# Performance work log

Measured on AMD Instinct MI355X. Metric: run time of the kernel, lower is better.

Reference implementation:

```python
"""Hybrid diffusion / flow-matching backbone: DEPTH layers over latent tokens plus an un-noised context prefix.

Inputs:
  x      (BATCH, SEQ, D_MODEL)     latent tokens on a flattened grid (row = t // GRID_W, col = t % GRID_W)
  c      (BATCH, D_MODEL)          conditioning vector (timestep + pooled condition)
  ctx    (BATCH, CTX_LEN, D_MODEL) context tokens (no grid, no position)
  c_ctx  (D_MODEL,)                learned modulation vector for context tokens
  plus per-layer parameters.
Even layers: multi-head latent attention (A) and differential attention (B) as parallel head groups
(one combined input projection, concatenated heads, one output projection).
Odd layers: grouped-query attention with QK-norm and 2-D axial rotary (C).
Every layer: PEER product-key single-neuron expert FFN.
Each sub-layer: pre-RMSNorm, adaLN shift/scale, gated residual.
Output: latent stream (BATCH, SEQ, D_MODEL).
"""
import math
import jax, jax.numpy as jnp
from jax import lax
import numpy as np

D_MODEL = 2048
BATCH = 2
SEQ = 8192
DEPTH = 4

GRID_W = 64
CTX_LEN = 256
Q_BLOCK = 128
ROPE_BASE = 10000.0
EPS = 1e-6
N_EVEN = (DEPTH + 1) // 2
N_ODD = DEPTH // 2

A_HEADS = 8
A_Q_LORA = 768
A_KV_LORA = 512
A_NOPE = 128
A_ROPE = 64
A_V = 128
A_QK = A_NOPE + A_ROPE

B_HEADS = 8
B_DIM = 64
B_V = 2 * B_DIM

AB_SIZES = (A_Q_LORA, A_KV_LORA, A_ROPE, B_HEADS * 2 * B_DIM, B_HEADS * 2 * B_DIM, B_HEADS * B_V)
AB_IN = sum(AB_SIZES)
AB_OUT = A_HEADS * A_V + B_HEADS * B_V

C_HEADS = 16
C_KV_HEADS = 4
C_GROUP = C_HEADS // C_KV_HEADS
C_DIM = 128
C_IN = (C_HEADS + 2 * C_KV_HEADS) * C_DIM
C_OUT = C_HEADS * C_DIM

P_HEADS = 8
N_KEYS = 128
N_EXPERTS = N_KEYS * N_KEYS
P_DQ = 256
P_TOPK = 16
P_CHUNK = 128


def rmsnorm(x, g):
    xf = x.astype(jnp.float32)
    y = xf * lax.rsqrt(jnp.mean(xf * xf, axis=-1, keepdims=True) + EPS)
    return (y * g.astype(jnp.float32)).astype(x.dtype)


def modulate(h, shift, scale):
    return h * (1 + scale) + shift


def axial_angles(rows, rot_dim):
    n_freq = rot_dim // 4
    freqs = ROPE_BASE ** (-jnp.arange(n_freq, dtype=jnp.float32) / n_freq)
    row = jnp.broadcast_to(jnp.arange(rows, dtype=jnp.float32)[:, None], (rows, GRID_W)).reshape(-1)
    col = jnp.broadcast_to(jnp.arange(GRID_W, dtype=jnp.float32)[None, :], (rows, GRID_W)).reshape(-1)
    return row[:, None] * freqs, col[:, None] * freqs


def rope_half(x, ang):
    half = x.shape[-1] // 2
    a = ang.reshape((ang.shape[0],) + (1,) * (x.ndim - 3) + (ang.shape[-1],))
    cos = jnp.cos(a).astype(x.dtype)
    sin = jnp.sin(a).astype(x.dtype)
    x1, x2 = x[..., :half], x[..., half:]
    return jnp.concatenate([x1 * cos - x2 * sin, x1 * sin + x2 * cos], axis=-1)


def axial_rope(x, ang):
    row_ang, col_ang = ang
    half = x.shape[-1] // 2
    return jnp.concatenate([rope_half(x[..., :half], row_ang), rope_half(x[..., half:], col_ang)], axis=-1)


def sweep_query_blocks(fn, q):
    b, s = q.shape[:2]
    nb = s // Q_BLOCK
    blocks = jnp.moveaxis(q.reshape((b, nb, Q_BLOCK) + q.shape[2:]), 1, 0)
    out = lax.map(fn, blocks)
    return jnp.moveaxis(out, 0, 1).reshape((b, s) + out.shape[3:])


def attend(q, k, v, scale):
    s = jnp.einsum('bqhgd,bkhd->bhgqk', q, k).astype(jnp.float32) * scale
    p = jax.nn.softmax(s, axis=-1).astype(v.dtype)
    return jnp.einsum('bhgqk,bkhd->bqhgd', p, v)


def diff_attend(q, k, v, lam, scale):
    s = jnp.einsum('bqhmd,bkhmd->bhmqk', q, k).astype(jnp.float32) * scale
    p = jax.nn.softmax(s, axis=-1)
    w = (p[:, :, 0] - lam * p[:, :, 1]).astype(v.dtype)
    return jnp.einsum('bhqk,bkhd->bqhd', w, v)


def mixer_ab(h, hz, w_in, g_cq, w_uq, g_ckv, w_ukv, g_qn_a, g_kn_a, lam_vec, g_qn_b, g_kn_b, g_sub,
             w_out, ang_a, ang_b, lam_init, ctx_out):
    split_at = [int(i) for i in np.cumsum(AB_SIZES)[:-1]]

    def project(u):
        bsz, n = u.shape[:2]
        c_q, c_kv, k_rope, bq, bk, bv = jnp.split(u @ w_in, split_at, axis=-1)
        qa = rmsnorm((rmsnorm(c_q, g_cq) @ w_uq).reshape(bsz, n, A_HEADS, A_QK), g_qn_a)
        kv = (rmsnorm(c_kv, g_ckv) @ w_ukv).reshape(bsz, n, A_HEADS, A_NOPE + A_V)
        k_rope = jnp.broadcast_to(k_rope[:, :, None, :], (bsz, n, A_HEADS, A_ROPE))
        ka = rmsnorm(jnp.concatenate([kv[..., :A_NOPE], k_rope], axis=-1), g_kn_a)
        va = kv[..., A_NOPE:]
        qb = rmsnorm(bq.reshape(bsz, n, B_HEADS, 2, B_DIM), g_qn_b)
        kb = rmsnorm(bk.reshape(bsz, n, B_HEADS, 2, B_DIM), g_kn_b)
        vb = bv.reshape(bsz, n, B_HEADS, B_V)
        return qa, ka, va, qb, kb, vb

    def rope_mla(t):
        return jnp.concatenate([t[..., :A_NOPE], axial_rope(t[..., A_NOPE:], ang_a)], axis=-1)

    qa, ka, va, qb, kb, vb = project(h)
    qaz, kaz, vaz, qbz, kbz, vbz = project(hz)
    qa, ka = rope_mla(qa), rope_mla(ka)
    qb, kb = axial_rope(qb, ang_b), axial_rope(kb, ang_b)
    ka_all = jnp.concatenate([ka, kaz], axis=1)
    va_all = jnp.concatenate([va, vaz], axis=1)
    kb_all = jnp.concatenate([kb, kbz], axis=1)
    vb_all = jnp.concatenate([vb, vbz], axis=1)
    lv = lam_vec.astype(jnp.float32)
    lam = jnp.exp(jnp.sum(lv[0] * lv[1])) - jnp.exp(jnp.sum(lv[2] * lv[3])) + lam_init
    sa = A_QK ** -0.5
    sb = B_DIM ** -0.5

    def merge(oa, ob):
        bsz, n = oa.shape[:2]
        ob = rmsnorm(ob, g_sub) * (1.0 - lam_init)
        return jnp.concatenate([oa.reshape(bsz, n, -1), ob.reshape(bsz, n, -1)], axis=-1) @ w_out

    oa = sweep_query_blocks(lambda q: attend(q[:, :, :, None], ka_all, va_all, sa)[:, :, :, 0], qa)
    ob = sweep_query_blocks(lambda q: diff_attend(q, kb_all, vb_all, lam, sb), qb)
    out_x = merge(oa, ob)
    out_z = None
    if ctx_out:
        out_z = merge(attend(qaz[:, :, :, None], kaz, vaz, sa)[:, :, :, 0],
                      diff_attend(qbz, kbz, vbz, lam, sb))
    return out_x, out_z


def mixer_c(h, hz, w_in, g_qn, g_kn, w_out, ang, ctx_out):
    def project(u):
        bsz, n = u.shape[:2]
        p = u @ w_in
        q = p[..., :C_HEADS * C_DIM].reshape(bsz, n, C_KV_HEADS, C_GROUP, C_DIM)
        k = p[..., C_HEADS * C_DIM:(C_HEADS + C_KV_HEADS) * C_DIM].reshape(bsz, n, C_KV_HEADS, C_DIM)
        v = p[..., (C_HEADS + C_KV_HEADS) * C_DIM:].reshape(bsz, n, C_KV_HEADS, C_DIM)
        return rmsnorm(q, g_qn), rmsnorm(k, g_kn), v

    q, k, v = project(h)
    qz, kz, vz = project(hz)
    q, k = axial_rope(q, ang), axial_rope(k, ang)
    k_all = jnp.concatenate([k, kz], axis=1)
    v_all = jnp.concatenate([v, vz], axis=1)
    scale = C_DIM ** -0.5
    bsz, n = h.shape[:2]
    o = sweep_query_blocks(lambda qb: attend(qb, k_all, v_all, scale), q)
    out_x = o.reshape(bsz, n, C_OUT) @ w_out
    out_z = None
    if ctx_out:
        out_z = attend(qz, kz, vz, scale).reshape(bsz, hz.shape[1], C_OUT) @ w_out
    return out_x, out_z


def peer(h, w_pq, sub_keys, expert_u, expert_v):
    bsz, n, d = h.shape
    tokens = h.reshape(-1, P_CHUNK, d)

    def chunk(hc):
        q = (hc @ w_pq).reshape(P_CHUNK, P_HEADS, 2, P_DQ // 2)
        s = jnp.einsum('chpd,hpnd->chpn', q, sub_keys).astype(jnp.float32)
        s_top, i_top = lax.top_k(s, P_TOPK)
        cand = (s_top[:, :, 0, :, None] + s_top[:, :, 1, None, :]).reshape(P_CHUNK, P_HEADS, P_TOPK * P_TOPK)
        cand_idx = (i_top[:, :, 0, :, None] * N_KEYS + i_top[:, :, 1, None, :]).reshape(P_CHUNK, P_HEADS, P_TOPK * P_TOPK)
        best, pos = lax.top_k(cand, P_TOPK)
        idx = jnp.take_along_axis(cand_idx, pos, axis=-1)
        g = jax.nn.softmax(best, axis=-1)
        u = jnp.take(expert_u, idx, axis=0)
        a = jnp.einsum('cd,chkd->chk', hc, u).astype(jnp.float32)
        w = (g * jax.nn.gelu(a)).astype(h.dtype)
        vsel = jnp.take(expert_v, idx, axis=0)
        return jnp.einsum('chk,chkd->cd', w, vsel)

    return lax.map(chunk, tokens).reshape(bsz, n, d)


def setup_inputs(seed: int = 0) -> dict:
    key = jax.random.key(seed)
    ks = iter(jax.random.split(key, 40))
    f32 = jnp.float32

    def nrm(shape, scale):
        return jax.random.normal(next(ks), shape, f32) * scale

    def gain(shape):
        return 1.0 + 0.02 * jax.random.normal(next(ks), shape, f32)

    D = D_MODEL
    return {
        "x": nrm((BATCH, SEQ, D), 1.0),
        "c": nrm((BATCH, D), 1.0),
        "ctx": nrm((BATCH, CTX_LEN, D), 1.0),
        "c_ctx": nrm((D,), 1.0),
        "w_mod": nrm((DEPTH, D, 6 * D), 0.5 * D ** -0.5),
        "b_mod": nrm((DEPTH, 6 * D), 0.02),
        "g_norm1": gain((DEPTH, D)),
        "g_norm2": gain((DEPTH, D)),
        "w_in_ab": nrm((N_EVEN, D, AB_IN), D ** -0.5),
        "g_cq": gain((N_EVEN, A_Q_LORA)),
        "w_uq": nrm((N_EVEN, A_Q_LORA, A_HEADS * A_QK), A_Q_LORA ** -0.5),
        "g_ckv": gain((N_EVEN, A_KV_LORA)),
        "w_ukv": nrm((N_EVEN, A_KV_LORA, A_HEADS * (A_NOPE + A_V)), A_KV_LORA ** -0.5),
        "g_qn_a": gain((N_EVEN, A_QK)),
        "g_kn_a": gain((N_EVEN, A_QK)),
        "lam_vec": nrm((N_EVEN, 4, B_DIM), 0.1),
        "g_qn_b": gain((N_EVEN, B_DIM)),
        "g_kn_b": gain((N_EVEN, B_DIM)),
        "g_sub_b": gain((N_EVEN, B_V)),
        "w_out_ab": nrm((N_EVEN, AB_OUT, D), AB_OUT ** -0.5),
        "w_in_c": nrm((N_ODD, D, C_IN), D ** -0.5),
        "g_qn_c": gain((N_ODD, C_DIM)),
        "g_kn_c": gain((N_ODD, C_DIM)),
        "w_out_c": nrm((N_ODD, C_OUT, D), C_OUT ** -0.5),
        "w_pq": nrm((DEPTH, D, P_HEADS * P_DQ), D ** -0.5),
        "sub_keys": nrm((DEPTH, P_HEADS, 2, N_KEYS, P_DQ // 2), (P_DQ // 2) ** -0.5),
        "expert_u": nrm((DEPTH, N_EXPERTS, D), D ** -0.5),
        "expert_v": nrm((DEPTH, N_EXPERTS, D), (P_HEADS * P_TOPK) ** -0.5),
    }


def reference(x, c, ctx, c_ctx, w_mod, b_mod, g_norm1, g_norm2, w_in_ab, g_cq, w_uq, g_ckv, w_ukv,
              g_qn_a, g_kn_a, lam_vec, g_qn_b, g_kn_b, g_sub_b, w_out_ab, w_in_c, g_qn_c, g_kn_c,
              w_out_c, w_pq, sub_keys, expert_u, expert_v):
    seq = x.shape[1]
    rows = seq // GRID_W
    ang_a = axial_angles(rows, A_ROPE)
    ang_b = axial_angles(rows, B_DIM)
    ang_c = axial_angles(rows, C_DIM)
    z = ctx
    sc = jax.nn.silu(c)
    sz = jax.nn.silu(c_ctx)
    for layer in range(DEPTH):
        last = layer == DEPTH - 1
        e = layer // 2
        mod_x = (sc @ w_mod[layer] + b_mod[layer])[:, None, :]
        mod_z = sz @ w_mod[layer] + b_mod[layer]
        sh1, sc1, gt1, sh2, sc2, gt2 = jnp.split(mod_x, 6, axis=-1)
        zsh1, zsc1, zgt1, zsh2, zsc2, zgt2 = jnp.split(mod_z, 6, axis=-1)

        h = modulate(rmsnorm(x, g_norm1[layer]), sh1, sc1)
        hz = modulate(rmsnorm(z, g_norm1[layer]), zsh1, zsc1)
        if layer % 2 == 0:
            lam_init = 0.8 - 0.6 * math.exp(-0.3 * layer)
            out_x, out_z = mixer_ab(h, hz, w_in_ab[e], g_cq[e], w_uq[e], g_ckv[e], w_ukv[e],
                                    g_qn_a[e], g_kn_a[e], lam_vec[e], g_qn_b[e], g_kn_b[e],
                                    g_sub_b[e], w_out_ab[e], ang_a, ang_b, lam_init, not last)
        else:
            out_x, out_z = mixer_c(h, hz, w_in_c[e], g_qn_c[e], g_kn_c[e], w_out_c[e], ang_c, not last)
        x = x + gt1 * out_x
        x = x + gt2 * peer(modulate(rmsnorm(x, g_norm2[layer]), sh2, sc2),
                           w_pq[layer], sub_keys[layer], expert_u[layer], expert_v[layer])
        if not last:
            z = z + zgt1 * out_z
            z = z + zgt2 * peer(modulate(rmsnorm(z, g_norm2[layer]), zsh2, zsc2),
                                w_pq[layer], sub_keys[layer], expert_u[layer], expert_v[layer])
    return x
```

## Files before the change

### kernel.hip

```cpp
#include <hip/hip_runtime.h>
#include <stdint.h>
#include <stdio.h>

#ifndef MK_PER_PHASE_LAUNCH
#define MK_PER_PHASE_LAUNCH 0
#endif

#ifndef MLA_QL
#define MLA_QL 0
#endif
#ifndef GQA_QL
#define GQA_QL 0
#endif
#ifndef QKT_GRP
#define QKT_GRP 12
#endif
#ifndef EB
#define EB 4
#endif
#ifndef PV_PIPE
#define PV_PIPE 0
#endif
#ifndef ATT_DBL
#define ATT_DBL 0
#endif
#ifndef ATT_PRIO
#define ATT_PRIO 1
#endif
#ifndef MLA_SD
#define MLA_SD 1
#endif
#ifndef GQA_SD
#define GQA_SD 2
#endif
#ifndef ATT_SEL
#define ATT_SEL 3
#endif
#ifndef PH_DOUBLE
#define PH_DOUBLE 0u
#endif
#ifndef PH_MASK
#define PH_MASK 0xFFFFFFFFu
#endif
#define LAS __attribute__((address_space(3)))
typedef unsigned short bf16_t;
typedef short bf16x8 __attribute__((ext_vector_type(8)));
typedef short s16x4 __attribute__((ext_vector_type(4)));
typedef float f32x4 __attribute__((ext_vector_type(4)));
typedef float f32x2 __attribute__((ext_vector_type(2)));
typedef float f32x16 __attribute__((ext_vector_type(16)));
typedef unsigned u32x4 __attribute__((ext_vector_type(4)));
typedef unsigned u32x2 __attribute__((ext_vector_type(2)));
typedef __bf16 bf16x2_t __attribute__((ext_vector_type(2)));

constexpr int DM = 2048, NB = 2, SEQ = 8192, DEPTH = 4, CTXL = 256;
constexpr int TL = NB * SEQ;
constexpr int TZ = NB * CTXL;
constexpr int TT = TL + TZ;
constexpr int KPB = SEQ + CTXL;
constexpr int AB_IN = 4416, AB_INP = 4608;
constexpr int C_IN = 3072;
constexpr int NEXP = 16384;
constexpr float EPS = 1e-6f;
constexpr float LOG2E = 1.4426950408889634f;

constexpr size_t al256(size_t x) { return (x + 255) / 256 * 256; }
constexpr size_t WS_CTL = 0, CTL_BYTES = 1u << 20;
constexpr size_t WS_MOD = WS_CTL + CTL_BYTES;
constexpr size_t WS_TAB16 = WS_MOD + al256((size_t)4 * 3 * 12288 * 4);
constexpr size_t WS_TAB32 = WS_TAB16 + al256((size_t)128 * 16 * 2 * 4);
constexpr size_t WS_LAM = WS_TAB32 + al256((size_t)128 * 32 * 2 * 4);
constexpr size_t WS_WINAB = WS_LAM + 256;
constexpr size_t WS_WUQ = WS_WINAB + (size_t)2 * AB_INP * DM * 2;
constexpr size_t WS_WUKV = WS_WUQ + (size_t)2 * 1536 * 768 * 2;
constexpr size_t WS_WOUTAB = WS_WUKV + (size_t)2 * 2048 * 512 * 2;
constexpr size_t WS_WINC = WS_WOUTAB + (size_t)2 * DM * DM * 2;
constexpr size_t WS_WOUTC = WS_WINC + (size_t)2 * C_IN * DM * 2;
constexpr size_t WS_WPQ = WS_WOUTC + (size_t)2 * DM * DM * 2;
constexpr size_t WS_SUBK = WS_WPQ + (size_t)4 * DM * DM * 2;
constexpr size_t WS_EU = WS_SUBK + (size_t)4 * 8 * 2 * 128 * 128 * 2;
constexpr int EROW = DM * 6 / 8;
constexpr size_t WS_EV = WS_EU + (size_t)4 * NEXP * DM;
constexpr size_t WS_SU = WS_EV + (size_t)4 * NEXP * DM;
constexpr size_t WS_SV = WS_SU + (size_t)4 * NEXP * 4;
constexpr size_t WS_X = WS_SV + (size_t)4 * NEXP * 4;
constexpr size_t WS_H = WS_X + (size_t)TT * DM * 4;
constexpr size_t WS_P1 = WS_H + (size_t)TT * DM * 2;
constexpr size_t WS_QA = WS_P1 + (size_t)TT * AB_INP * 2;
constexpr size_t WS_KV = WS_QA + (size_t)TT * 1536 * 2;
constexpr size_t WS_Q1 = WS_KV + (size_t)TT * 2048 * 2;
constexpr size_t WS_K1 = WS_Q1 + (size_t)TT * 2048 * 2;
constexpr size_t WS_V1 = WS_K1 + (size_t)TT * 1536 * 2;
constexpr size_t WS_Q2 = WS_V1 + (size_t)TT * 1024 * 2;
constexpr size_t WS_K2 = WS_Q2 + (size_t)TT * 1024 * 2;
constexpr size_t WS_V2 = WS_K2 + (size_t)TT * 1024 * 2;
constexpr size_t WS_OF = WS_V2 + (size_t)TT * 1024 * 2;
constexpr size_t WS_AO = WS_OF + (size_t)TT * 3072 * 4;
constexpr size_t WS_PQ = WS_AO + (size_t)TT * DM * 2;
constexpr size_t WS_PIDX = WS_PQ + (size_t)TT * DM * 2;
constexpr size_t WS_PG = WS_PIDX + (size_t)TT * 128 * 4;
constexpr size_t WS_END = WS_PG + (size_t)TT * 128 * 4;

constexpr int LDS_MAIN = 157696;
constexpr int LDS_MISC = LDS_MAIN;
constexpr int LDS_BYTES = LDS_MAIN + 4096;

__device__ __forceinline__ unsigned cvt_pk_bf16(float lo, float hi) { unsigned r; asm("v_cvt_pk_bf16_f32 %0, %1, %2" : "=v"(r) : "v"(lo), "v"(hi)); return r; }
__device__ __forceinline__ float bf_lo(unsigned w) { return __uint_as_float(w << 16); }
__device__ __forceinline__ float bf_hi(unsigned w) { return __uint_as_float(w & 0xffff0000u); }
template <int M> __device__ __forceinline__ float swz_xor(float v) { return __int_as_float(__builtin_amdgcn_ds_swizzle(__float_as_int(v), (M << 10) | 0x1f)); }
__device__ __forceinline__ float xor32_partner(float v, int lane) {
    const auto rr = __builtin_amdgcn_permlane32_swap(__float_as_uint(v), __float_as_uint(v), false, false);
    return __uint_as_float(lane < 32 ? rr[1] : rr[0]);
}
__device__ __forceinline__ float hw_sum(float v) {
    v += swz_xor<16>(v); v += swz_xor<8>(v); v += swz_xor<4>(v); v += swz_xor<2>(v); v += swz_xor<1>(v);
    return v;
}
__device__ __forceinline__ float wave_sum(float v) {
    v = hw_sum(v);
    const auto rr = __builtin_amdgcn_permlane32_swap(__float_as_uint(v), __float_as_uint(v), false, false);
    return __uint_as_float(rr[0]) + __uint_as_float(rr[1]);
}
__device__ __forceinline__ float wave_max(float v) {
    v = fmaxf(v, swz_xor<16>(v)); v = fmaxf(v, swz_xor<8>(v)); v = fmaxf(v, swz_xor<4>(v)); v = fmaxf(v, swz_xor<2>(v)); v = fmaxf(v, swz_xor<1>(v));
    const auto rr = __builtin_amdgcn_permlane32_swap(__float_as_uint(v), __float_as_uint(v), false, false);
    return fmaxf(__uint_as_float(rr[0]), __uint_as_float(rr[1]));
}
__device__ __forceinline__ int mbcnt64(unsigned long long m) { return (int)__builtin_amdgcn_mbcnt_hi((unsigned)(m >> 32), __builtin_amdgcn_mbcnt_lo((unsigned)m, 0u)); }
__device__ __forceinline__ int fresh_lane() { int l; asm volatile("v_mbcnt_lo_u32_b32 %0, -1, 0\n\tv_mbcnt_hi_u32_b32 %0, -1, %0" : "=v"(l)); return l; }
__device__ __forceinline__ int krow_of(int t) { return t < TL ? (t >> 13) * KPB + (t & (SEQ - 1)) : ((t - TL) >> 8) * KPB + SEQ + ((t - TL) & (CTXL - 1)); }
__device__ __forceinline__ int vsel_of_row(int t) { return t < SEQ ? 0 : (t < TL ? 1 : 2); }

#define XB_TMO      128
#define XB_XCNT(j)  (256  + 64 * (j))
#define XB_XSUB(j)  (1280 + 64 * (j))
#define XB_XGEN(j)  (2304 + 64 * (j))
#define XB_TOP      3328
#define XB_TOPGEN   3392
#define XCD_BAR_WORDS 3456
#define XB_SPIN_CAP (1u << 27)
__device__ __forceinline__ unsigned xb_ld(unsigned* p)              { return __hip_atomic_load(p, __ATOMIC_RELAXED, __HIP_MEMORY_SCOPE_AGENT); }
__device__ __forceinline__ unsigned xb_add(unsigned* p, unsigned v) { return __hip_atomic_fetch_add(p, v, __ATOMIC_RELAXED, __HIP_MEMORY_SCOPE_AGENT); }
__device__ __forceinline__ unsigned xb_xcc_id() { return (unsigned)__builtin_amdgcn_s_getreg((3 << 11) | 20) & 0xFu; }
#define XB_SPIN(cond, bar) do { unsigned _sp = 0; while (cond) { __builtin_amdgcn_s_sleep(1); \
    if ((++_sp & 255u) == 0u) { if (xb_ld(&(bar)[XB_TMO])) break; if (_sp > XB_SPIN_CAP) { atomicAdd(&(bar)[XB_TMO], 1u); break; } } } } while (0)
struct XcdBarrier { unsigned* bar; unsigned x; volatile LAS unsigned* st; };
__device__ __forceinline__ XcdBarrier xcd_barrier_post(unsigned* bar, volatile LAS unsigned* st) {
    XcdBarrier b; b.bar = bar; b.x = xb_xcc_id(); b.st = st;
    if (threadIdx.x == 0) (void)xb_add(&bar[XB_XCNT(b.x)], 1u);
    return b;
}
__device__ __forceinline__ void xcd_barrier_complete(unsigned* bar, unsigned x, unsigned& nloc, unsigned& nx) {
    asm volatile("" : "+s"(x));
    const unsigned G = gridDim.x * gridDim.y * gridDim.z;
    unsigned sum, cnt, mine, sp = 0u;
    for (;;) {
        sum = 0u; cnt = 0u; mine = 0u;
#pragma unroll
        for (unsigned j = 0; j < 16; ++j) { const unsigned c = xb_ld(&bar[XB_XCNT(j)]); sum += c; cnt += (c > 0u) ? 1u : 0u; mine = (j == x) ? c : mine; }
        if (sum == G) break;
        __builtin_amdgcn_s_sleep(1);
        if ((++sp & 255u) == 0u) { if (xb_ld(&bar[XB_TMO])) break; if (sp > XB_SPIN_CAP) { atomicAdd(&bar[XB_TMO], 1u); break; } }
    }
    nloc = mine > 0u ? mine : 1u; nx = cnt > 0u ? cnt : 1u;
}
__device__ __forceinline__ void xcd_barrier(const XcdBarrier& b, const bool thread0  ) {
    asm volatile("s_waitcnt vmcnt(0)" ::: "memory");
    __syncthreads();
    if (thread0) {
        unsigned* bar = b.bar;
        __builtin_amdgcn_s_waitcnt(0);
        unsigned nloc = b.st[0], nx = b.st[1];
        if (nloc == 0u) { xcd_barrier_complete(bar, b.x, nloc, nx); b.st[0] = nloc; b.st[1] = nx; }
        const unsigned old = xb_add(&bar[XB_XSUB(b.x)], 1u);
        const unsigned gen = old / nloc;
        if (old + 1u == (gen + 1u) * nloc) {
            __builtin_amdgcn_fence(__ATOMIC_RELEASE, "agent");
            asm volatile("s_waitcnt vmcnt(0)" ::: "memory");
            const unsigned og = xb_add(&bar[XB_TOP], 1u);
            const unsigned tg = og / nx;
            if (og + 1u == (tg + 1u) * nx) xb_add(&bar[XB_TOPGEN], 1u);
            else XB_SPIN(xb_ld(&bar[XB_TOPGEN]) == tg, bar);
            __builtin_amdgcn_fence(__ATOMIC_ACQUIRE, "agent");
            xb_add(&bar[XB_XGEN(b.x)], 1u);
            asm volatile("s_waitcnt vmcnt(0)" ::: "memory");
        } else {
            XB_SPIN(xb_ld(&bar[XB_XGEN(b.x)]) == gen, bar);
            __builtin_amdgcn_fence(__ATOMIC_ACQUIRE, "agent");
            asm volatile("s_waitcnt vmcnt(0)" ::: "memory");
        }
    }
    __syncthreads();
}

namespace pg8 {
constexpr int BM = 256, BK = 64, HALF = 128, HTB = HALF * BK * 2, STAGE_BYTES = 8 * HTB, NXCD = 8, WGM = 8;
__host__ __device__ __forceinline__ int lds_byte(int r, int c) { const int st = (r >> 4) * 2 + (c >> 5), rr = r & 15, cc = c & 31, ob = rr * 64 + cc * 2; return st * 1024 + (ob ^ (((ob >> 9) & 1) << 5)); }
__host__ __device__ __forceinline__ void stage_rc(int b, int& R, int& C) { const int st = b / 1024, sb = b % 1024, swz = sb ^ (((sb >> 9) & 1) << 5); R = (st >> 1) * 16 + swz / 64; C = (st & 1) * 32 + (swz % 64) / 2; }
__host__ __device__ __forceinline__ int perm32(int rho) { const int n = rho >> 4, i = rho & 15; return 8 * (i >> 2) + 4 * n + (i & 3); }
struct Unit { int pm, pn; };
struct Gemm { const bf16_t* A; const bf16_t* Bt; int M, N, K, lda; };
struct StaticOrder {
    int nM, nN, nwg, G, c;
    __host__ __device__ void init(int M, int N, int G_, int c_) { nM = M / BM; nN = N / BM; nwg = nM * nN; G = G_; c = c_; }
    __host__ __device__ bool next(int i, Unit& u) const {
        const long L = (long)i * G + c; if (L >= nwg) return false;
        int wgid = (int)L; { const int q = nwg / NXCD, r = nwg % NXCD, xcd = wgid % NXCD, off = wgid / NXCD; wgid = (xcd < r ? xcd * (q + 1) : r * (q + 1) + (xcd - r) * q) + off; }
        const int nig = WGM * nN, gid = wgid / nig, fm = gid * WGM, gsz = (nM - fm) < WGM ? (nM - fm) : WGM;
        u.pm = fm + ((wgid % nig) % gsz); u.pn = (wgid % nig) / gsz; return true;
    }
    __device__ __forceinline__ void a_ready(const Unit&) const {}
    __device__ __forceinline__ void done(const Unit&) const {}
};
struct EpiBf16 {
    static constexpr bool PERM = true;
    bf16_t* O; int ldc;
    __device__ __forceinline__ void operator()(const f32x4 (&acc)[2][2][4][2], const Unit& u, int wr, int wc, int fr, int fq) const {
        const int row0 = u.pm * BM + wr * 64 + fr; const int col0 = u.pn * BM + wc * 32 + 8 * fq;
#pragma unroll
        for (int ai = 0; ai < 2; ++ai)
#pragma unroll
            for (int m = 0; m < 4; ++m) { bf16_t* rowp = O + (size_t)(row0 + ai * HALF + m * 16) * ldc + col0;
#pragma unroll
                for (int bj = 0; bj < 2; ++bj) { const f32x4 v0 = acc[ai][bj][m][0], v1 = acc[ai][bj][m][1];
                    u32x4 w; w.x = cvt_pk_bf16(v0[0], v0[1]); w.y = cvt_pk_bf16(v0[2], v0[3]); w.z = cvt_pk_bf16(v1[0], v1[1]); w.w = cvt_pk_bf16(v1[2], v1[3]);
                    *(u32x4*)(rowp + bj * HALF) = w; } }
    }
};
struct EpiResid {
    static constexpr bool PERM = false;
    float* X; const float* modl; int chunk;
    __device__ __forceinline__ void operator()(const f32x4 (&acc)[2][2][4][2], const Unit& u, int wr, int wc, int fr, int fq) const {
        const int row0 = u.pm * BM + wr * 64 + fr, col0 = u.pn * BM + wc * 32 + 4 * fq;
        const int vs = u.pm < 32 ? 0 : (u.pm < 64 ? 1 : 2);
        const float* gate = modl + (size_t)vs * 12288 + chunk * 2048 + col0;
        f32x4 gv[2][2];
#pragma unroll
        for (int bj = 0; bj < 2; ++bj)
#pragma unroll
            for (int n = 0; n < 2; ++n) gv[bj][n] = *(const f32x4*)(gate + bj * HALF + n * 16);
#pragma unroll
        for (int ai = 0; ai < 2; ++ai)
#pragma unroll
            for (int m = 0; m < 4; ++m) { float* rowp = X + (size_t)(row0 + ai * HALF + m * 16) * DM + col0;
#pragma unroll
                for (int bj = 0; bj < 2; ++bj)
#pragma unroll
                    for (int n = 0; n < 2; ++n) { float* p = rowp + bj * HALF + n * 16; const f32x4 xo = *(const f32x4*)p; *(f32x4*)p = xo + gv[bj][n] * acc[ai][bj][m][n]; } }
    }
};

template <class Epi, class Sched>
__device__ __forceinline__ void gemm_phase(LAS unsigned char* lds, const Gemm g, const Sched& S, const Epi& E, int tid_in) {
    const int tid_l = tid_in * 64 + fresh_lane();
    const int tid = tid_l, wid = tid_in  , lane = tid & 63, wr = wid >> 2, wc = wid & 3, fr = lane & 15, fq = lane >> 4;
    const int K = g.K, nt = K / BK, lda = g.lda;
    unsigned voffA[2], voffB[2];
#pragma unroll
    for (int i = 0; i < 2; ++i) { int R, C; stage_rc(tid * 16 + i * 8192, R, C); const int Rb = Epi::PERM ? ((R & ~31) + perm32(R & 31)) : R;
        voffA[i] = (unsigned)(R * lda + C) * 2u; voffB[i] = (unsigned)(Rb * K + C) * 2u; }
    const size_t kstep = (size_t)(BK * 2);
    const size_t hstepA = (size_t)HALF * lda * 2, hstepB = (size_t)HALF * K * 2;
    const size_t tstepA = 2 * hstepA, tstepB = 2 * hstepB;
    const unsigned ldsw = (unsigned)wid * 1024u;
    const int aoff = lds_byte(wr * 64 + fr, fq * 8), boff = lds_byte(wc * 32 + fr, fq * 8);
#define PG8_SA(b, h) (((b) * 2 + (h)) * HTB)
#define PG8_SB(b, h) ((4 + (b) * 2 + (h)) * HTB)
#define PG8_STAGE(bufoff, gbase, voff) do { _Pragma("unroll") for (int _i = 0; _i < 2; ++_i) \
        __builtin_amdgcn_global_load_lds((const unsigned*)((const char*)(gbase) + (voff)[_i]), (LAS unsigned*)(lds + (bufoff) + ldsw + _i * 8192), 16, 0, 0); } while (0)
#define PG8_LDA(dst, b, h) do { _Pragma("unroll") for (int m = 0; m < 4; ++m) _Pragma("unroll") for (int k = 0; k < 2; ++k) dst[m][k] = *(const LAS bf16x8*)(lds + PG8_SA(b, h) + aoff + m * 2048 + k * 1024); } while (0)
#define PG8_LDB(dst, b, h) do { _Pragma("unroll") for (int n = 0; n < 2; ++n) _Pragma("unroll") for (int k = 0; k < 2; ++k) dst[n][k] = *(const LAS bf16x8*)(lds + PG8_SB(b, h) + boff + n * 2048 + k * 1024); } while (0)
#define PG8_MMA(ai, bj, At, Bt) do { __builtin_amdgcn_s_setprio(1); _Pragma("unroll") for (int m = 0; m < 4; ++m) _Pragma("unroll") for (int n = 0; n < 2; ++n) _Pragma("unroll") for (int k = 0; k < 2; ++k) \
        acc[ai][bj][m][n] = __builtin_amdgcn_mfma_f32_16x16x32_bf16(Bt[n][k], At[m][k], acc[ai][bj][m][n], 0, 0, 0); __builtin_amdgcn_s_setprio(0); } while (0)
#define PG8_WAIT_V(n) asm volatile("s_waitcnt vmcnt(" #n ")" ::: "memory")
#define PG8_WAIT_L(n) asm volatile("s_waitcnt lgkmcnt(" #n ")" ::: "memory")
#define PG8_BAR __builtin_amdgcn_s_barrier()
#define PG8_SCHED __builtin_amdgcn_sched_barrier(0)
    Unit cur, nxt; int ui = 0;
    if (!S.next(0, cur)) return;
    f32x4 acc[2][2][4][2];
#pragma unroll
    for (int a = 0; a < 2; ++a)
#pragma unroll
        for (int b = 0; b < 2; ++b)
#pragma unroll
            for (int m = 0; m < 4; ++m)
#pragma unroll
                for (int n = 0; n < 2; ++n) acc[a][b][m][n] = (f32x4){0.f, 0.f, 0.f, 0.f};
    bf16x8 At[4][2], B0[2][2], B1[2][2];
    const char* cA = (const char*)g.A + (size_t)cur.pm * tstepA; const char* cB = (const char*)g.Bt + (size_t)cur.pn * tstepB;
    S.a_ready(cur);
    PG8_STAGE(PG8_SB(0, 0), cB, voffB); PG8_STAGE(PG8_SA(0, 0), cA, voffA); PG8_STAGE(PG8_SB(0, 1), cB + hstepB, voffB); PG8_STAGE(PG8_SA(0, 1), cA + hstepA, voffA);
    if (wr == 1) PG8_BAR;
    PG8_WAIT_V(4); PG8_BAR;
    PG8_STAGE(PG8_SB(1, 0), cB + kstep, voffB); PG8_STAGE(PG8_SA(1, 0), cA + kstep, voffA); PG8_STAGE(PG8_SB(1, 1), cB + hstepB + kstep, voffB);
    PG8_WAIT_V(6); PG8_BAR;
    for (;;) {
        const bool has_next = S.next(ui + 1, nxt);
        const char* nA = has_next ? (const char*)g.A + (size_t)nxt.pm * tstepA : cA; const char* nB = has_next ? (const char*)g.Bt + (size_t)nxt.pn * tstepB : cB;
        for (int t = 0; t < nt; t += 2) {
            const bool last = (t == nt - 2);
            const char* a1 = cA + (size_t)(t + 1) * kstep;
            const char* a2 = last ? nA : cA + (size_t)(t + 2) * kstep; const char* b2 = last ? nB : cB + (size_t)(t + 2) * kstep;
            const char* a3 = a2 + kstep; const char* b3 = b2 + kstep;
            if (last && has_next) S.a_ready(nxt);
            PG8_LDB(B0, 0, 0); PG8_SCHED; PG8_LDA(At, 0, 0); PG8_STAGE(PG8_SA(1, 1), a1 + hstepA, voffA);
            PG8_WAIT_L(8); PG8_BAR; PG8_WAIT_L(0); PG8_MMA(0, 0, At, B0); PG8_BAR; PG8_SCHED;
            PG8_LDB(B1, 0, 1); PG8_STAGE(PG8_SB(0, 0), b2, voffB);
            PG8_BAR; PG8_WAIT_L(0); PG8_MMA(0, 1, At, B1); PG8_BAR;
            PG8_LDA(At, 0, 1); PG8_STAGE(PG8_SA(0, 0), a2, voffA);
            PG8_BAR; PG8_WAIT_L(0); PG8_MMA(1, 0, At, B0); PG8_BAR; PG8_SCHED;
            PG8_STAGE(PG8_SB(0, 1), b2 + hstepB, voffB);
            PG8_WAIT_V(6); PG8_BAR; PG8_MMA(1, 1, At, B1); PG8_BAR;
            PG8_LDB(B0, 1, 0); PG8_SCHED; PG8_LDA(At, 1, 0); PG8_STAGE(PG8_SA(0, 1), a2 + hstepA, voffA);
            PG8_WAIT_L(8); PG8_BAR; PG8_WAIT_L(0); PG8_MMA(0, 0, At, B0); PG8_BAR; PG8_SCHED;
            PG8_LDB(B1, 1, 1); PG8_STAGE(PG8_SB(1, 0), b3, voffB);
            PG8_BAR; PG8_WAIT_L(0); PG8_MMA(0, 1, At, B1); PG8_BAR;
            PG8_LDA(At, 1, 1); PG8_STAGE(PG8_SA(1, 0), a3, voffA);
            PG8_BAR; PG8_WAIT_L(0); PG8_MMA(1, 0, At, B0); PG8_BAR; PG8_SCHED;
            PG8_STAGE(PG8_SB(1, 1), b3 + hstepB, voffB);
            PG8_WAIT_V(6); PG8_BAR; PG8_MMA(1, 1, At, B1); PG8_BAR;
        }
        E(acc, cur, wr, wc, fr, fq); S.done(cur);
        if (!has_next) break;
#pragma unroll
        for (int a = 0; a < 2; ++a)
#pragma unroll
            for (int b = 0; b < 2; ++b)
#pragma unroll
                for (int m = 0; m < 4; ++m)
#pragma unroll
                    for (int n = 0; n < 2; ++n) acc[a][b][m][n] = (f32x4){0.f, 0.f, 0.f, 0.f};
        cur = nxt; cA = nA; cB = nB; ++ui;
    }
    PG8_WAIT_V(0);
    if (wr == 0) PG8_BAR;
    PG8_BAR;
#undef PG8_SA
#undef PG8_SB
#undef PG8_STAGE
#undef PG8_LDA
#undef PG8_LDB
#undef PG8_MMA
#undef PG8_WAIT_V
#undef PG8_WAIT_L
#undef PG8_BAR
#undef PG8_SCHED
}
}

namespace att {
constexpr int NW = 8, QBLK = 32, KVBLK = 64, DV = 128;
constexpr float THR = 8.f;
constexpr int SHM_V = KVBLK * DV * 2;
#define SBAR() __builtin_amdgcn_sched_barrier(0)
__device__ __forceinline__ int crow(int r, int hi) { return (r & 3) + 8 * (r >> 2) + 4 * hi; }
__device__ __forceinline__ unsigned cvtpk(float lo, float hi) { unsigned r; asm volatile("v_cvt_pk_bf16_f32 %0, %1, %2" : "=v"(r) : "v"(lo), "v"(hi)); return r; }
__device__ __forceinline__ void partialSM(f32x16& p0, f32x16& p1, float& m_reg, float& mn, float& alpha, const float C, const float thr_raw) {
    float pmax = p0[0];
#pragma unroll
    for (int r = 1; r < 16; ++r) pmax = fmaxf(pmax, p0[r]);
#pragma unroll
    for (int r = 0; r < 16; ++r) pmax = fmaxf(pmax, p1[r]);
    { auto rr = __builtin_amdgcn_permlane32_swap(__float_as_uint(pmax), __float_as_uint(pmax), false, false);
      pmax = fmaxf(__uint_as_float(rr[0]), __uint_as_float(rr[1])); }
    if (__builtin_expect(__all(pmax - m_reg <= thr_raw), 1)) { mn = m_reg; alpha = 1.f; }
    else { mn = fmaxf(m_reg, pmax); alpha = __builtin_amdgcn_exp2f((m_reg - mn) * C); m_reg = mn; }
    const float mnC = -mn * C;
#pragma unroll
    for (int r = 0; r < 16; ++r) p0[r] = fmaf(p0[r], C, mnC);
#pragma unroll
    for (int r = 0; r < 16; ++r) p1[r] = fmaf(p1[r], C, mnC);
#pragma unroll
    for (int r = 0; r < 16; ++r) p0[r] = __builtin_amdgcn_exp2f(p0[r]);
}
__device__ __forceinline__ void finishSM(f32x16& p0, f32x16& p1, float alpha, float& l_reg, bf16x8& pa0, bf16x8& pa1, bf16x8& pa2, bf16x8& pa3) {
#pragma unroll
    for (int r = 0; r < 16; ++r) p1[r] = __builtin_amdgcn_exp2f(p1[r]);
    float ps = 0;
#pragma unroll
    for (int r = 0; r < 16; ++r) ps += p0[r];
#pragma unroll
    for (int r = 0; r < 16; ++r) ps += p1[r];
    { auto rr = __builtin_amdgcn_permlane32_swap(__float_as_uint(ps), __float_as_uint(ps), false, false);
      ps = __uint_as_float(rr[0]) + __uint_as_float(rr[1]); }
    l_reg = l_reg * alpha + ps;
#define PK4(P, BASE, OUT) do { unsigned a0 = cvtpk(P[BASE + 0], P[BASE + 1]), a1 = cvtpk(P[BASE + 2], P[BASE + 3]);   \
    unsigned b0 = cvtpk(P[BASE + 4], P[BASE + 5]), b1 = cvtpk(P[BASE + 6], P[BASE + 7]);                              \
    auto r0 = __builtin_amdgcn_permlane32_swap(a0, b0, false, false); auto r1 = __builtin_amdgcn_permlane32_swap(a1, b1, false, false); \
    u32x4 w = {r0[0], r1[0], r0[1], r1[1]}; OUT = *reinterpret_cast<bf16x8*>(&w); } while (0)
    PK4(p0, 0, pa0); PK4(p0, 8, pa1); PK4(p1, 0, pa2); PK4(p1, 8, pa3);
#undef PK4
}
__device__ __forceinline__ void partialSM_nm(f32x16& p0) {
#pragma unroll
    for (int r = 0; r < 16; ++r) p0[r] = __builtin_amdgcn_exp2f(p0[r]);
}
template <int DQK, int QL>
__device__ __forceinline__ void qkt(f32x16& p0, f32x16& p1, const char* Ks, const bf16x8 (&qr)[DQK / 16 - QL], const char* qpark, int r32, int hi) {
    constexpr int RS = DQK * 2 + 16, NQR = DQK / 16 - QL, GRP = (DQK > 128) ? QKT_GRP : DQK / 16;
    p0 = f32x16{}; p1 = f32x16{};
#pragma unroll
    for (int g0 = 0; g0 < DQK / 16; g0 += GRP) {
#pragma unroll
        for (int d0 = g0; d0 < g0 + GRP; ++d0) { const int cb = (d0 * 16 + hi * 8) * 2;
            const bf16x8 b0 = *reinterpret_cast<const bf16x8*>(Ks + r32 * RS + cb);
            const bf16x8 b1 = *reinterpret_cast<const bf16x8*>(Ks + (32 + r32) * RS + cb);
            bf16x8 qf; if (d0 < NQR) qf = qr[d0 < NQR ? d0 : 0]; else qf = *reinterpret_cast<const bf16x8*>(qpark + (d0 - NQR) * 1024);
            p0 = __builtin_amdgcn_mfma_f32_32x32x16_bf16(b0, qf, p0, 0, 0, 0);
            p1 = __builtin_amdgcn_mfma_f32_32x32x16_bf16(b1, qf, p1, 0, 0, 0); }
        if (g0 + GRP < DQK / 16) SBAR();
    }
}
__device__ __forceinline__ int v_st(int k, int c) { const int kk = (k & ~0xC) | ((k & 4) << 1) | ((k & 8) >> 1); return ((kk >> 3) * 4 + (c >> 5)) * 512 + ((kk & 7) * 32 + (c & 31)) * 2; }
__device__ __forceinline__ int v_rd_base(int lane) { return ((lane & 3) << 3) | (((lane >> 2) & 3) << 6) | (((lane >> 4) & 1) << 5) | (((lane >> 5) & 1) << 8); }
constexpr int v_rd_off(int d0, int ks, int half) { return d0 * 512 + ks * 4096 + half * 2048; }
template <int OFF> __device__ __forceinline__ s16x4 tr_read(int vb) {
    s16x4 r; asm volatile("ds_read_b64_tr_b16 %0, %1 offset:%2" : "=&v"(r) : "v"(vb), "i"(OFF) : "memory"); return r;
}
template <int D0> __device__ __forceinline__ void pv_one(f32x16& od, int vb, bf16x8 pa0, bf16x8 pa1, bf16x8 pa2, bf16x8 pa3) {
    const s16x4 l0 = tr_read<v_rd_off(D0, 0, 0)>(vb), h0 = tr_read<v_rd_off(D0, 0, 1)>(vb), l1 = tr_read<v_rd_off(D0, 1, 0)>(vb), h1 = tr_read<v_rd_off(D0, 1, 1)>(vb);
    const s16x4 l2 = tr_read<v_rd_off(D0, 2, 0)>(vb), h2 = tr_read<v_rd_off(D0, 2, 1)>(vb), l3 = tr_read<v_rd_off(D0, 3, 0)>(vb), h3 = tr_read<v_rd_off(D0, 3, 1)>(vb);
    asm volatile("s_waitcnt lgkmcnt(0)" ::: "memory"); SBAR();
#define PK(L, H) (bf16x8){L[0], L[1], L[2], L[3], H[0], H[1], H[2], H[3]}
    od = __builtin_amdgcn_mfma_f32_32x32x16_bf16(pa0, PK(l0, h0), od, 0, 0, 0);
    od = __builtin_amdgcn_mfma_f32_32x32x16_bf16(pa1, PK(l1, h1), od, 0, 0, 0);
    od = __builtin_amdgcn_mfma_f32_32x32x16_bf16(pa2, PK(l2, h2), od, 0, 0, 0);
    od = __builtin_amdgcn_mfma_f32_32x32x16_bf16(pa3, PK(l3, h3), od, 0, 0, 0);
#undef PK
}
__device__ __forceinline__ void pv_d0(f32x16* o, int vb, bf16x8 pa0, bf16x8 pa1, bf16x8 pa2, bf16x8 pa3) {
    pv_one<0>(o[0], vb, pa0, pa1, pa2, pa3); pv_one<1>(o[1], vb, pa0, pa1, pa2, pa3); pv_one<2>(o[2], vb, pa0, pa1, pa2, pa3); pv_one<3>(o[3], vb, pa0, pa1, pa2, pa3);
}
struct VFrag { s16x4 l0, h0, l1, h1, l2, h2, l3, h3; };
template <int D0> __device__ __forceinline__ void pv_rd(VFrag& f, int vb) {
    f.l0 = tr_read<v_rd_off(D0, 0, 0)>(vb); f.h0 = tr_read<v_rd_off(D0, 0, 1)>(vb); f.l1 = tr_read<v_rd_off(D0, 1, 0)>(vb); f.h1 = tr_read<v_rd_off(D0, 1, 1)>(vb);
    f.l2 = tr_read<v_rd_off(D0, 2, 0)>(vb); f.h2 = tr_read<v_rd_off(D0, 2, 1)>(vb); f.l3 = tr_read<v_rd_off(D0, 3, 0)>(vb); f.h3 = tr_read<v_rd_off(D0, 3, 1)>(vb);
}
__device__ __forceinline__ void pv_mm(f32x16& od, const VFrag& f, bf16x8 pa0, bf16x8 pa1, bf16x8 pa2, bf16x8 pa3) {
#define PK(L, H) (bf16x8){L[0], L[1], L[2], L[3], H[0], H[1], H[2], H[3]}
    od = __builtin_amdgcn_mfma_f32_32x32x16_bf16(pa0, PK(f.l0, f.h0), od, 0, 0, 0);
    od = __builtin_amdgcn_mfma_f32_32x32x16_bf16(pa1, PK(f.l1, f.h1), od, 0, 0, 0);
    od = __builtin_amdgcn_mfma_f32_32x32x16_bf16(pa2, PK(f.l2, f.h2), od, 0, 0, 0);
    od = __builtin_amdgcn_mfma_f32_32x32x16_bf16(pa3, PK(f.l3, f.h3), od, 0, 0, 0);
#undef PK
}
__device__ __forceinline__ void pv_d0_pipe(f32x16* o, int vb, bf16x8 pa0, bf16x8 pa1, bf16x8 pa2, bf16x8 pa3) {
    VFrag fa, fb;
    pv_rd<0>(fa, vb); pv_rd<1>(fb, vb);
    asm volatile("s_waitcnt lgkmcnt(8)" ::: "memory"); SBAR(); pv_mm(o[0], fa, pa0, pa1, pa2, pa3); SBAR();
    pv_rd<2>(fa, vb);
    asm volatile("s_waitcnt lgkmcnt(8)" ::: "memory"); SBAR(); pv_mm(o[1], fb, pa0, pa1, pa2, pa3); SBAR();
    pv_rd<3>(fb, vb);
    asm volatile("s_waitcnt lgkmcnt(8)" ::: "memory"); SBAR(); pv_mm(o[2], fa, pa0, pa1, pa2, pa3); SBAR();
    asm volatile("s_waitcnt lgkmcnt(0)" ::: "memory"); SBAR(); pv_mm(o[3], fb, pa0, pa1, pa2, pa3);
}
template <int DQK> struct ScaleOf { static constexpr float scale = DQK == 192 ? 0.07216878364870322f : (DQK == 128 ? 0.08838834764831845f : 0.125f); };
template <int DQK, int SDEPTH, int QL, bool NOMAX, int ldq, int ldk, int ldv, int ldo>
__device__ __forceinline__ void attn_body(const bf16_t* __restrict__ Qb, const bf16_t* __restrict__ Kh, const bf16_t* __restrict__ Vh,
                                          bf16_t* __restrict__ Ob, int seq, char* lds, int tid_in, const float negMC) {
    constexpr float C = 1.0f, thr_raw = THR * 1.4426950408889634f;
    constexpr int RS = DQK * 2 + 16  , SHM_K = KVBLK * RS, NKP = DQK / 64, KPR = DQK / 8;
    const int tid_l = tid_in * 64 + fresh_lane();
    const int tid = tid_l, wid = tid_in  , lane = tid & 63, r32 = lane & 31, hi = lane >> 5;
    char* V_lds = lds; char* K_lds = lds + 2 * SHM_V;
    float* ws = (float*)(lds + 2 * SHM_V + 2 * SHM_K) + wid * 64; float* li_l = ws; float* al_l = ws + 32;
    constexpr int NQR = DQK / 16 - QL;
    char* qpark = lds + 2 * SHM_V + 2 * SHM_K + 2048 + wid * (QL * 1024) + lane * 16;
    float m_reg = -1e30f, l_reg = 0; f32x16 o[4] = {}; bf16x8 qr[NQR];
    const bf16_t* Qw = Qb + (size_t)(wid * QBLK + r32) * ldq + hi * 8;
#pragma unroll
    for (int d0 = 0; d0 < NQR; ++d0) qr[d0] = *reinterpret_cast<const bf16x8*>(Qw + d0 * 16);
#pragma unroll
    for (int d0 = 0; d0 < QL; ++d0) *(bf16x8*)(qpark + d0 * 1024) = *reinterpret_cast<const bf16x8*>(Qw + (NQR + d0) * 16);
    const int sr = tid >> 4, sc = (tid & 15) * 8, vst0 = v_st(sr, sc), vst1 = v_st(32 + sr, sc);
    int koff[NKP], klds[NKP];
#pragma unroll
    for (int i = 0; i < NKP; ++i) { const int row = tid >> 3, c8 = (tid & 7) + 8 * i; koff[i] = row * ldk + c8 * 8; klds[i] = row * RS + c8 * 16; }
    const int vb0 = (int)(uintptr_t)V_lds + v_rd_base(lane);
    bf16x8 sv0[SDEPTH], sv1[SDEPTH], sk[SDEPTH][NKP];
#define SLOAD(i, k0) do { sv0[i] = *reinterpret_cast<const bf16x8*>(&Vh[(size_t)((k0) + sr) * ldv + sc]); sv1[i] = *reinterpret_cast<const bf16x8*>(&Vh[(size_t)((k0) + 32 + sr) * ldv + sc]); \
    _Pragma("unroll") for (int _q = 0; _q < NKP; ++_q) sk[i][_q] = *reinterpret_cast<const bf16x8*>(&Kh[(size_t)(k0) * ldk + koff[_q]]); } while (0)
#define SWRITE(b, i) do { *(bf16x8*)(V_lds + (b) * SHM_V + vst0) = sv0[i]; *(bf16x8*)(V_lds + (b) * SHM_V + vst1) = sv1[i]; \
    _Pragma("unroll") for (int _q = 0; _q < NKP; ++_q) *(bf16x8*)(K_lds + (b) * SHM_K + klds[_q]) = sk[i][_q]; } while (0)
#define SWAIT() do { if constexpr (SDEPTH == 2) { if constexpr (NKP == 1) asm volatile("s_waitcnt vmcnt(3)" ::: "memory"); else if constexpr (NKP == 2) asm volatile("s_waitcnt vmcnt(4)" ::: "memory"); else asm volatile("s_waitcnt vmcnt(5)" ::: "memory"); } \
    else asm volatile("s_waitcnt vmcnt(0)" ::: "memory"); } while (0)
#define PVD0(...) do { if constexpr (PV_PIPE != 0) pv_d0_pipe(__VA_ARGS__); else pv_d0(__VA_ARGS__); } while (0)
#define RESC(a) do { if constexpr (!NOMAX) if (__any((a) < 1.f)) { if (hi == 0) al_l[r32] = (a); asm volatile("s_waitcnt lgkmcnt(0)" ::: "memory"); \
    _Pragma("unroll") for (int d = 0; d < 4; ++d) _Pragma("unroll") for (int r = 0; r < 16; ++r) o[d][r] *= al_l[crow(r, hi)]; } } while (0)
    f32x16 pA0, pA1, pB0, pB1; float mnA, mnB, alA, alB; bf16x8 pa0, pa1, pa2, pa3; const int NT = seq / KVBLK;
    if (ATT_PRIO && wid >= 4) __builtin_amdgcn_s_setprio(1);
    constexpr int SE = 0, SO = SDEPTH - 1;
    SLOAD(SE, 0); asm volatile("s_waitcnt vmcnt(0)" ::: "memory"); SWRITE(0, SE); __syncthreads();
    qkt<DQK, QL>(pA0, pA1, K_lds, qr, qpark, r32, hi); if constexpr (NOMAX) { partialSM_nm(pA0); alA = 1.f; } else partialSM(pA0, pA1, m_reg, mnA, alA, C, thr_raw);
    SLOAD(SO, KVBLK); if constexpr (SDEPTH == 2) { if (2 < NT) SLOAD(SE, 2 * KVBLK); }
    SWAIT(); SWRITE(1, SO); __syncthreads();
    for (int j = 1; j + 1 < NT; j += 2) {
        SBAR(); qkt<DQK, QL>(pB0, pB1, K_lds + SHM_K, qr, qpark, r32, hi);
        finishSM(pA0, pA1, alA, l_reg, pa0, pa1, pa2, pa3); SBAR();
        SLOAD(SO, (j + SDEPTH) * KVBLK); SBAR();
        PVD0(o, vb0, pa0, pa1, pa2, pa3); if constexpr (NOMAX) { partialSM_nm(pB0); alB = 1.f; } else partialSM(pB0, pB1, m_reg, mnB, alB, C, thr_raw);
        __syncthreads(); SWAIT(); SWRITE(0, SE);
        RESC(alB); __syncthreads();
        SBAR(); qkt<DQK, QL>(pA0, pA1, K_lds, qr, qpark, r32, hi);
        finishSM(pB0, pB1, alB, l_reg, pa0, pa1, pa2, pa3); SBAR();
        if (SDEPTH == 1 || j + 3 < NT) SLOAD(SE, (j + 1 + SDEPTH) * KVBLK); SBAR();
        PVD0(o, vb0 + SHM_V, pa0, pa1, pa2, pa3); if constexpr (NOMAX) { partialSM_nm(pA0); alA = 1.f; } else partialSM(pA0, pA1, m_reg, mnA, alA, C, thr_raw);
        __syncthreads(); SWAIT(); SWRITE(1, SO);
        RESC(alA); __syncthreads();
    }
    SBAR(); qkt<DQK, QL>(pB0, pB1, K_lds + SHM_K, qr, qpark, r32, hi);
    finishSM(pA0, pA1, alA, l_reg, pa0, pa1, pa2, pa3); SBAR();
    PVD0(o, vb0, pa0, pa1, pa2, pa3); if constexpr (NOMAX) { partialSM_nm(pB0); alB = 1.f; } else partialSM(pB0, pB1, m_reg, mnB, alB, C, thr_raw);
    __syncthreads(); RESC(alB);
    finishSM(pB0, pB1, alB, l_reg, pa0, pa1, pa2, pa3); SBAR();
    PVD0(o, vb0 + SHM_V, pa0, pa1, pa2, pa3);
    if (ATT_PRIO) __builtin_amdgcn_s_setprio(0);
    if (hi == 0) li_l[r32] = l_reg; asm volatile("s_waitcnt lgkmcnt(0)" ::: "memory");
    float rli[16];
#pragma unroll
    for (int r = 0; r < 16; ++r) rli[r] = __builtin_amdgcn_rcpf(li_l[crow(r, hi)]);
    bf16_t* Ow = Ob + (size_t)(wid * QBLK) * ldo + (r32 & ~1);
    const bool odd = (r32 & 1) != 0;
#pragma unroll
    for (int r = 0; r < 16; r += 2) { const int orow = crow(r, hi) + (odd ? 1 : 0);
#pragma unroll
        for (int d0 = 0; d0 < 4; ++d0) { const float a = o[d0][r] * rli[r], b = o[d0][r + 1] * rli[r + 1];
            const float recv = swz_xor<1>(odd ? a : b);
            const unsigned w = odd ? cvtpk(recv, b) : cvtpk(a, recv);
            *(unsigned*)(Ow + (size_t)orow * ldo + d0 * 32) = w; } }
    __syncthreads();
#undef SLOAD
#undef SWRITE
#undef SWAIT
#undef RESC
#undef PVD0
}
template <int DQK, int QL, int ldq, int ldk, int ldv, int ldo>
__device__ __forceinline__ void attn_body_simple(const bf16_t* __restrict__ Qb, const bf16_t* __restrict__ Kh, const bf16_t* __restrict__ Vh,
                                                 bf16_t* __restrict__ Ob, int seq, char* lds, int tid_in) {
    constexpr float C = 1.0f, thr_raw = THR * 1.4426950408889634f;
    constexpr int RS = DQK * 2 + 16  , SHM_K = KVBLK * RS, NKP = DQK / 64, KPR = DQK / 8;
    const int tid_l = tid_in * 64 + fresh_lane();
    const int tid = tid_l, wid = tid_in  , lane = tid & 63, r32 = lane & 31, hi = lane >> 5;
    char* V_lds = lds; char* K_lds = lds + 2 * SHM_V;
    float* ws = (float*)(lds + 2 * SHM_V + 2 * SHM_K) + wid * 64; float* li_l = ws; float* al_l = ws + 32;
    constexpr int NQR = DQK / 16 - QL;
    char* qpark = lds + 2 * SHM_V + 2 * SHM_K + 2048 + wid * (QL * 1024) + lane * 16;
    float m_reg = -1e30f, l_reg = 0; f32x16 o[4] = {}; bf16x8 qr[NQR];
    const bf16_t* Qw = Qb + (size_t)(wid * QBLK + r32) * ldq + hi * 8;
#pragma unroll
    for (int d0 = 0; d0 < NQR; ++d0) qr[d0] = *reinterpret_cast<const bf16x8*>(Qw + d0 * 16);
#pragma unroll
    for (int d0 = 0; d0 < QL; ++d0) *(bf16x8*)(qpark + d0 * 1024) = *reinterpret_cast<const bf16x8*>(Qw + (NQR + d0) * 16);
    const int sr = tid >> 4, sc = (tid & 15) * 8, vst0 = v_st(sr, sc), vst1 = v_st(32 + sr, sc);
    int koff[NKP], klds[NKP];
#pragma unroll
    for (int i = 0; i < NKP; ++i) { const int row = tid >> 3, c8 = (tid & 7) + 8 * i; koff[i] = row * ldk + c8 * 8; klds[i] = row * RS + c8 * 16; }
    const int vb0 = (int)(uintptr_t)V_lds + v_rd_base(lane);
    bf16x8 sv0, sv1, sk[NKP];
#define SLOAD(k0) do { sv0 = *reinterpret_cast<const bf16x8*>(&Vh[(size_t)((k0) + sr) * ldv + sc]); sv1 = *reinterpret_cast<const bf16x8*>(&Vh[(size_t)((k0) + 32 + sr) * ldv + sc]); \
    _Pragma("unroll") for (int _q = 0; _q < NKP; ++_q) sk[_q] = *reinterpret_cast<const bf16x8*>(&Kh[(size_t)(k0) * ldk + koff[_q]]); } while (0)
#define SWRITE(b) do { *(bf16x8*)(V_lds + (b) * SHM_V + vst0) = sv0; *(bf16x8*)(V_lds + (b) * SHM_V + vst1) = sv1; \
    _Pragma("unroll") for (int _q = 0; _q < NKP; ++_q) *(bf16x8*)(K_lds + (b) * SHM_K + klds[_q]) = sk[_q]; } while (0)
#define RESC(a) do { if (__any((a) < 1.f)) { if (hi == 0) al_l[r32] = (a); asm volatile("s_waitcnt lgkmcnt(0)" ::: "memory"); \
    _Pragma("unroll") for (int d = 0; d < 4; ++d) _Pragma("unroll") for (int r = 0; r < 16; ++r) o[d][r] *= al_l[crow(r, hi)]; } } while (0)
    const int NT = seq / KVBLK;
    SLOAD(0); asm volatile("s_waitcnt vmcnt(0)" ::: "memory"); SWRITE(0); __syncthreads();
    for (int j = 0; j < NT; ++j) {
        const int b = j & 1;
        if (j + 1 < NT) SLOAD((j + 1) * KVBLK);
        SBAR();
        f32x16 p0, p1; float mn, al; bf16x8 pa0, pa1, pa2, pa3;
        { const char* Ks = K_lds + b * SHM_K; p0 = f32x16{}; p1 = f32x16{};
#pragma unroll
          for (int d0 = 0; d0 < DQK / 16; ++d0) { const int cb = (d0 * 16 + hi * 8) * 2;
              const bf16x8 b0 = *reinterpret_cast<const bf16x8*>(Ks + r32 * RS + cb);
              const bf16x8 b1 = *reinterpret_cast<const bf16x8*>(Ks + (32 + r32) * RS + cb);
              bf16x8 qf; if (d0 < NQR) qf = qr[d0 < NQR ? d0 : 0]; else qf = *(const bf16x8*)(qpark + (d0 - NQR) * 1024);
              p0 = __builtin_amdgcn_mfma_f32_32x32x16_bf16(b0, qf, p0, 0, 0, 0);
              p1 = __builtin_amdgcn_mfma_f32_32x32x16_bf16(b1, qf, p1, 0, 0, 0); } }
        partialSM(p0, p1, m_reg, mn, al, C, thr_raw);
        RESC(al);
        finishSM(p0, p1, al, l_reg, pa0, pa1, pa2, pa3); SBAR();
        pv_d0(o, vb0 + b * SHM_V, pa0, pa1, pa2, pa3);
        if (j + 1 < NT) { asm volatile("s_waitcnt vmcnt(0)" ::: "memory"); SWRITE(b ^ 1); }
        __syncthreads();
    }
    if (hi == 0) li_l[r32] = l_reg; asm volatile("s_waitcnt lgkmcnt(0)" ::: "memory");
    float rli[16];
#pragma unroll
    for (int r = 0; r < 16; ++r) rli[r] = __builtin_amdgcn_rcpf(li_l[crow(r, hi)]);
    bf16_t* Ow = Ob + (size_t)(wid * QBLK) * ldo + (r32 & ~1);
    const bool odd = (r32 & 1) != 0;
#pragma unroll
    for (int r = 0; r < 16; r += 2) { const int orow = crow(r, hi) + (odd ? 1 : 0);
#pragma unroll
        for (int d0 = 0; d0 < 4; ++d0) { const float a = o[d0][r] * rli[r], b = o[d0][r + 1] * rli[r + 1];
            const float recv = swz_xor<1>(odd ? a : b);
            const unsigned w = odd ? cvtpk(recv, b) : cvtpk(a, recv);
            *(unsigned*)(Ow + (size_t)orow * ldo + d0 * 32) = w; } }
    __syncthreads();
#undef SLOAD
#undef SWRITE
#undef RESC
}
}

struct Params {
    const float* x; const float* c; const float* ctx; const float* c_ctx; const float* w_mod; const float* b_mod; const float* g_norm1; const float* g_norm2;
    const float* w_in_ab; const float* g_cq; const float* w_uq; const float* g_ckv; const float* w_ukv; const float* g_qn_a; const float* g_kn_a; const float* lam_vec;
    const float* g_qn_b; const float* g_kn_b; const float* g_sub_b; const float* w_out_ab; const float* w_in_c; const float* g_qn_c; const float* g_kn_c; const float* w_out_c;
    const float* w_pq; const float* sub_keys; const float* expert_u; const float* expert_v;
    float* out; unsigned char* ws; int ph_lo, ph_hi;
};

typedef const __attribute__((address_space(4))) Params CParams;
struct Ctx {
    int tid, lane, wid, G, vcu, bx;
    unsigned char* ws; char* lds;
};

__device__ __forceinline__ void tconv(const Ctx& F, const float* src, bf16_t* dst, const float* gain, int nmat, int K, int N, int Npad) {
    float* tile = (float*)(F.lds + 32768);
    const int ntn = Npad / 64, ntk = K / 64, per = ntn * ntk, total = per * nmat;
    for (int it = F.vcu; it < total; it += F.G) {
        const int mat = it / per, rem = it % per, tn = rem / ntk, tk = rem % ntk, k0 = tk * 64, n0 = tn * 64;
        const float* s = src + (size_t)mat * K * N; bf16_t* d = dst + (size_t)mat * Npad * K;
        __syncthreads();
        { const int r = F.tid >> 4, c4 = (F.tid & 15) * 4;
#pragma unroll
          for (int i = 0; i < 2; ++i) { const int rr = r + i * 32; f32x4 v = (f32x4){0.f, 0.f, 0.f, 0.f};
              if (n0 + c4 < N) v = *(const f32x4*)(s + (size_t)(k0 + rr) * N + n0 + c4);
              tile[rr * 65 + c4 + 0] = v[0]; tile[rr * 65 + c4 + 1] = v[1]; tile[rr * 65 + c4 + 2] = v[2]; tile[rr * 65 + c4 + 3] = v[3]; } }
        __syncthreads();
        { const int n = F.tid >> 3, kc = (F.tid & 7) * 8; float v[8];
#pragma unroll
          for (int e = 0; e < 8; ++e) { v[e] = tile[(kc + e) * 65 + n]; if (gain) v[e] *= gain[(size_t)mat * K + k0 + kc + e]; }
          u32x4 w; w.x = cvt_pk_bf16(v[0], v[1]); w.y = cvt_pk_bf16(v[2], v[3]); w.z = cvt_pk_bf16(v[4], v[5]); w.w = cvt_pk_bf16(v[6], v[7]);
          *(u32x4*)(d + (size_t)(n0 + n) * K + k0 + kc) = w; }
    }
}
__device__ __forceinline__ void cvt_flat(const Ctx& F, const float* src, bf16_t* dst, size_t n8) {
    for (size_t i = (size_t)F.vcu * 512 + F.tid; i < n8; i += (size_t)F.G * 512) {
        const f32x4 a = *(const f32x4*)(src + i * 8), b = *(const f32x4*)(src + i * 8 + 4);
        u32x4 w; w.x = cvt_pk_bf16(a[0], a[1]); w.y = cvt_pk_bf16(a[2], a[3]); w.z = cvt_pk_bf16(b[0], b[1]); w.w = cvt_pk_bf16(b[2], b[3]);
        *(u32x4*)(dst + i * 8) = w;
    }
}
typedef unsigned v6u __attribute__((ext_vector_type(6)));
typedef float v32f __attribute__((ext_vector_type(32)));
typedef float v16f __attribute__((ext_vector_type(16)));
__device__ __forceinline__ float fp6_val(int c) { return c < 8 ? c * 0.125f : (c < 16 ? 1.f + (c - 8) * 0.125f : (c < 24 ? 2.f + (c - 16) * 0.25f : 4.f + (c - 24) * 0.5f)); }
__device__ __forceinline__ int fp6_code(float x) { return x < 1.f ? (int)(x * 8.f + 0.5f) : (x < 2.f ? 8 + (int)((x - 1.f) * 8.f + 0.5f) : (x < 4.f ? 16 + (int)((x - 2.f) * 4.f + 0.5f) : 24 + (int)((x - 4.f) * 2.f + 0.5f))); }
__device__ __forceinline__ void cvt_rows_fp6(const Ctx& F, const float* src, unsigned char* dst, float* descale, int R) {
    float* stg = (float*)(F.lds + 65536) + F.wid * (64 * 33);
    int* permL = (int*)(F.lds + 65536 + 8 * 64 * 33 * 4) + F.wid * 32;
    float fac;
    {   v16f lo, hi;
#pragma unroll
        for (int i = 0; i < 16; ++i) { lo[i] = fp6_val(i); hi[i] = fp6_val(16 + i); }
        const v6u w = __builtin_amdgcn_cvt_scalef32_2xpk16_fp6_f32(lo, hi, 1.0f);
        const v32f f = __builtin_amdgcn_cvt_scalef32_pk32_f32_fp6(w, 1.0f);
        float mx = 0.f;
#pragma unroll
        for (int j = 0; j < 32; ++j) mx = fmaxf(mx, f[j]);
        fac = mx * (1.f / 7.5f);
        const float inv = fac > 0.f ? 1.f / fac : 1.f;
        if (F.lane == 0) {
#pragma unroll
            for (int j = 0; j < 32; ++j) permL[j] = fp6_code(f[j] * inv) & 31; }
        asm volatile("s_waitcnt lgkmcnt(0)" ::: "memory"); __builtin_amdgcn_wave_barrier(); asm volatile("" ::: "memory");
    }
    for (int row = F.vcu * 8 + F.wid; row < R; row += F.G * 8) {
        const float* s = src + (size_t)row * DM + F.lane * 32; f32x4 v[8]; float am = 0.f;
#pragma unroll
        for (int i = 0; i < 8; ++i) { v[i] = *(const f32x4*)(s + i * 4);
#pragma unroll
            for (int e = 0; e < 4; ++e) am = fmaxf(am, fabsf(v[i][e])); }
        am = wave_max(am);
        const float sc = am > 0.f ? 7.f / am : 1.f;
#pragma unroll
        for (int i = 0; i < 8; ++i)
#pragma unroll
            for (int e = 0; e < 4; ++e) stg[F.lane * 33 + permL[i * 4 + e]] = v[i][e] * sc;
        asm volatile("s_waitcnt lgkmcnt(0)" ::: "memory"); __builtin_amdgcn_wave_barrier(); asm volatile("" ::: "memory");
        v16f lo, hi;
#pragma unroll
        for (int i = 0; i < 16; ++i) { lo[i] = stg[F.lane * 33 + i]; hi[i] = stg[F.lane * 33 + 16 + i]; }
        asm volatile("s_waitcnt lgkmcnt(0)" ::: "memory"); __builtin_amdgcn_wave_barrier(); asm volatile("" ::: "memory");
        const v6u w = __builtin_amdgcn_cvt_scalef32_2xpk16_fp6_f32(lo, hi, 1.0f);
        u32x2* d = (u32x2*)(dst + (size_t)row * EROW + F.lane * 24);
        d[0] = (u32x2){w[0], w[1]}; d[1] = (u32x2){w[2], w[3]}; d[2] = (u32x2){w[4], w[5]};
        if (F.lane == 0) descale[row] = (am > 0.f ? am * (1.f / 7.f) : 1.f) / (fac > 0.f ? fac : 1.f);
    }
}
__device__ __forceinline__ float silu_f(float v) { return v / (1.f + __expf(-v)); }

__device__ __forceinline__ void prologue_phase(const Ctx& F, CParams& P) {
    unsigned char* ws = F.ws;
    {
        float* sv = (float*)F.lds;
        float* part = (float*)(F.lds + 24576);
        for (int i = F.tid; i < 3 * DM; i += 512) { const int v = i / DM, k = i % DM; const float cv = v < 2 ? P.c[v * DM + k] : P.c_ctx[k]; sv[i] = silu_f(cv); }
        __syncthreads();
        float* mod = (float*)(ws + WS_MOD);
        for (int it = F.vcu; it < DEPTH * 192; it += F.G) {
            const int l = it / 192, n0 = (it % 192) * 64;
            const float* wp = P.w_mod + ((size_t)l * DM + F.wid * 256) * 12288 + n0 + F.lane;
            float a0 = 0.f, a1 = 0.f, a2 = 0.f;
#pragma unroll 8
            for (int k = 0; k < 256; ++k) { const float w = wp[(size_t)k * 12288]; const int kk = F.wid * 256 + k; a0 += sv[kk] * w; a1 += sv[DM + kk] * w; a2 += sv[2 * DM + kk] * w; }
            part[(F.wid * 3 + 0) * 64 + F.lane] = a0; part[(F.wid * 3 + 1) * 64 + F.lane] = a1; part[(F.wid * 3 + 2) * 64 + F.lane] = a2;
            __syncthreads();
            if (F.wid < 3) { float s = 0.f;
#pragma unroll
                for (int w = 0; w < 8; ++w) s += part[(w * 3 + F.wid) * 64 + F.lane];
                mod[((size_t)l * 3 + F.wid) * 12288 + n0 + F.lane] = s + P.b_mod[(size_t)l * 12288 + n0 + F.lane]; }
            __syncthreads();
        }
    }
    if (F.vcu == 0) {
        float* t16 = (float*)(ws + WS_TAB16); float* t32 = (float*)(ws + WS_TAB32);
        for (int i = F.tid; i < 128 * 16; i += 512) { const int pos = i >> 4, f = i & 15; const float fr = powf(10000.f, -(float)f / 16.f); const float a = (float)pos * fr; float s, c; sincosf(a, &s, &c); t16[i * 2] = c; t16[i * 2 + 1] = s; }
        for (int i = F.tid; i < 128 * 32; i += 512) { const int pos = i >> 5, f = i & 31; const float fr = powf(10000.f, -(float)f / 32.f); const float a = (float)pos * fr; float s, c; sincosf(a, &s, &c); t32[i * 2] = c; t32[i * 2 + 1] = s; }
        if (F.wid == 2) { float* bnd = (float*)(ws + WS_LAM) + 4;
            for (int e2 = 0; e2 < 2; ++e2) {
                float ga = 0.f, gb = 0.f, gc = 0.f, gd = 0.f, ge = 0.f, gf = 0.f;
                for (int i = F.lane; i < 192; i += 64) { ga = fmaxf(ga, fabsf(P.g_qn_a[e2 * 192 + i])); gb = fmaxf(gb, fabsf(P.g_kn_a[e2 * 192 + i])); }
                gc = fabsf(P.g_qn_b[e2 * 64 + F.lane]); gd = fabsf(P.g_kn_b[e2 * 64 + F.lane]);
                for (int i = F.lane; i < 128; i += 64) { ge = fmaxf(ge, fabsf(P.g_qn_c[e2 * 128 + i])); gf = fmaxf(gf, fabsf(P.g_kn_c[e2 * 128 + i])); }
                ga = wave_max(ga); gb = wave_max(gb); gc = wave_max(gc); gd = wave_max(gd); ge = wave_max(ge); gf = wave_max(gf);
                if (F.lane == 0) { bnd[(2 * e2) * 2 + 0] = 1.03f * 13.856406f * ga * gb;
                                   bnd[(2 * e2) * 2 + 1] = 1.03f * 8.f * gc * gd;
                                   bnd[(2 * e2 + 1) * 2 + 0] = 1.03f * 11.313708f * ge * gf;
                                   bnd[(2 * e2 + 1) * 2 + 1] = 0.f; } } }
        if (F.wid < 2) { const float* lv = P.lam_vec + F.wid * 256; const float d1 = wave_sum(lv[F.lane] * lv[64 + F.lane]), d2 = wave_sum(lv[128 + F.lane] * lv[192 + F.lane]);
            const float lam_init = 0.8f - 0.6f * expf(-0.3f * (float)(2 * F.wid));
            if (F.lane == 0) ((float*)(ws + WS_LAM))[F.wid] = expf(d1) - expf(d2) + lam_init; }
    }
    tconv(F, P.w_in_ab, (bf16_t*)(ws + WS_WINAB), nullptr, 2, DM, AB_IN, AB_INP);
    tconv(F, P.w_uq, (bf16_t*)(ws + WS_WUQ), P.g_cq, 2, 768, 1536, 1536);
    tconv(F, P.w_ukv, (bf16_t*)(ws + WS_WUKV), P.g_ckv, 2, 512, 2048, 2048);
    tconv(F, P.w_out_ab, (bf16_t*)(ws + WS_WOUTAB), nullptr, 2, DM, DM, DM);
    tconv(F, P.w_in_c, (bf16_t*)(ws + WS_WINC), nullptr, 2, DM, C_IN, C_IN);
    tconv(F, P.w_out_c, (bf16_t*)(ws + WS_WOUTC), nullptr, 2, DM, DM, DM);
    tconv(F, P.w_pq, (bf16_t*)(ws + WS_WPQ), nullptr, 4, DM, DM, DM);
    cvt_flat(F, P.sub_keys, (bf16_t*)(ws + WS_SUBK), (size_t)4 * 8 * 2 * 128 * 128 / 8);
    cvt_rows_fp6(F, P.expert_u, ws + WS_EU, (float*)(ws + WS_SU), 4 * NEXP);
    cvt_rows_fp6(F, P.expert_v, ws + WS_EV, (float*)(ws + WS_SV), 4 * NEXP);
}

__device__ __forceinline__ void norm_phase(const Ctx& F, CParams& P, int layer, int which  , int m_rows) {
    float* X = (float*)(F.ws + WS_X); bf16_t* H = (bf16_t*)(F.ws + WS_H);
    const float* mod = (const float*)(F.ws + WS_MOD) + (size_t)layer * 3 * 12288;
    const float* gn = (which ? P.g_norm2 : P.g_norm1) + (size_t)layer * DM;
    const bool from_in = (layer == 0 && which == 0);
    for (int t = F.vcu * 8 + F.wid; t < m_rows; t += F.G * 8) {
        const int vs = vsel_of_row(t);
        const float* src = from_in ? (t < TL ? P.x + (size_t)t * DM : P.ctx + (size_t)(t - TL) * DM) : X + (size_t)t * DM;
        const float* shf = mod + (size_t)vs * 12288 + (which ? 3 : 0) * DM; const float* scl = shf + DM;
        f32x4 v[8]; float ss = 0.f;
#pragma unroll
        for (int j = 0; j < 8; ++j) { v[j] = *(const f32x4*)(src + j * 256 + F.lane * 4); ss += v[j][0] * v[j][0] + v[j][1] * v[j][1] + v[j][2] * v[j][2] + v[j][3] * v[j][3]; }
        ss = wave_sum(ss);
        const float rstd = rsqrtf(ss * (1.f / DM) + EPS);
#pragma unroll
        for (int j = 0; j < 8; ++j) { const int c = j * 256 + F.lane * 4;
            if (from_in) *(f32x4*)(X + (size_t)t * DM + c) = v[j];
            const f32x4 g = *(const f32x4*)(gn + c), sc = *(const f32x4*)(scl + c), sh = *(const f32x4*)(shf + c);
            f32x4 y;
#pragma unroll
            for (int e = 0; e < 4; ++e) y[e] = (v[j][e] * rstd * g[e]) * (1.f + sc[e]) + sh[e];
            u32x2 w; w.x = cvt_pk_bf16(y[0], y[1]); w.y = cvt_pk_bf16(y[2], y[3]);
            *(u32x2*)(H + (size_t)t * DM + c) = w; }
    }
}

__device__ __forceinline__ float grp16_sum(float v) { v += swz_xor<8>(v); v += swz_xor<4>(v); v += swz_xor<2>(v); v += swz_xor<1>(v); return v; }
__device__ __forceinline__ void rope4(float (&x)[4], int q16, int row, int col, const float* t16) {
    const int seg = q16 >> 3, f0 = (q16 & 3) * 4, pos = seg ? col : row; const bool first = (q16 & 7) < 4;
    const f32x4 c0 = *(const f32x4*)(t16 + (pos * 16 + f0) * 2), c1 = *(const f32x4*)(t16 + (pos * 16 + f0) * 2 + 4);
    const float cs[4] = {c0[0], c0[2], c1[0], c1[2]}, sn[4] = {c0[1], c0[3], c1[1], c1[3]};
#pragma unroll
    for (int e = 0; e < 4; ++e) { const float p = swz_xor<4>(x[e]); x[e] = first ? x[e] * cs[e] - p * sn[e] : p * sn[e] + x[e] * cs[e]; }
}
__device__ __forceinline__ void rope8(float (&x)[8], int q16, int row, int col, const float* t32) {
    const int seg = q16 >> 3, f0 = (q16 & 3) * 8, pos = seg ? col : row; const bool first = (q16 & 7) < 4;
    const float* tp = t32 + (pos * 32 + f0) * 2;
#pragma unroll
    for (int q = 0; q < 4; ++q) { const f32x4 c = *(const f32x4*)(tp + q * 4);
#pragma unroll
        for (int s = 0; s < 2; ++s) { const int e = q * 2 + s; const float cs = c[s * 2], sn = c[s * 2 + 1]; const float p = swz_xor<4>(x[e]); x[e] = first ? x[e] * cs - p * sn : p * sn + x[e] * cs; } }
}
__device__ __forceinline__ void ld8bf(const bf16_t* p, float (&x)[8]) { const u32x4 w = *(const u32x4*)p;
#pragma unroll
    for (int q = 0; q < 4; ++q) { x[q * 2] = bf_lo(w[q]); x[q * 2 + 1] = bf_hi(w[q]); } }
__device__ __forceinline__ void ld4bf(const bf16_t* p, float (&x)[4]) { const u32x2 w = *(const u32x2*)p; x[0] = bf_lo(w.x); x[1] = bf_hi(w.x); x[2] = bf_lo(w.y); x[3] = bf_hi(w.y); }
__device__ __forceinline__ void st8bf(bf16_t* p, const float (&x)[8]) { u32x4 w; w.x = cvt_pk_bf16(x[0], x[1]); w.y = cvt_pk_bf16(x[2], x[3]); w.z = cvt_pk_bf16(x[4], x[5]); w.w = cvt_pk_bf16(x[6], x[7]); *(u32x4*)p = w; }
__device__ __forceinline__ void st4bf(bf16_t* p, const float (&x)[4]) { u32x2 w; w.x = cvt_pk_bf16(x[0], x[1]); w.y = cvt_pk_bf16(x[2], x[3]); *(u32x2*)p = w; }

__device__ __forceinline__ void qkv_even_phase(const Ctx& F, CParams& P, int e) {
    const bf16_t* P1 = (const bf16_t*)(F.ws + WS_P1); const bf16_t* QA = (const bf16_t*)(F.ws + WS_QA); const bf16_t* KV = (const bf16_t*)(F.ws + WS_KV);
    bf16_t* Qm = (bf16_t*)(F.ws + WS_Q1); bf16_t* Km = (bf16_t*)(F.ws + WS_K1); bf16_t* Vm = (bf16_t*)(F.ws + WS_V1);
    bf16_t* Qd = (bf16_t*)(F.ws + WS_Q2); bf16_t* Kd = (bf16_t*)(F.ws + WS_K2); bf16_t* Vd = (bf16_t*)(F.ws + WS_V2);
    const float* t16 = (const float*)(F.ws + WS_TAB16);
    const float* gqa = P.g_qn_a + e * 192; const float* gka = P.g_kn_a + e * 192; const float* gqb = P.g_qn_b + e * 64; const float* gkb = P.g_kn_b + e * 64;
    const int q16 = F.lane & 15, grp = F.lane >> 4;
    float gq_n[8], gq_r[4], gk_n[8], gk_r[4], gqd[4], gkd[4];
#pragma unroll
    for (int i = 0; i < 8; ++i) { gq_n[i] = gqa[q16 * 8 + i]; gk_n[i] = gka[q16 * 8 + i]; }
#pragma unroll
    for (int i = 0; i < 4; ++i) { gq_r[i] = gqa[128 + q16 * 4 + i]; gk_r[i] = gka[128 + q16 * 4 + i]; gqd[i] = gqb[q16 * 4 + i]; gkd[i] = gkb[q16 * 4 + i]; }
    for (int t = F.vcu * 8 + F.wid; t < TT; t += F.G * 8) {
        const bool latent = t < TL; const int s = t & (SEQ - 1), row = s >> 6, col = s & 63; const int kr = krow_of(t);
        const bf16_t* p1 = P1 + (size_t)t * AB_INP;
        float ss = 0.f;
#pragma unroll
        for (int j = 0; j < 3; ++j) { float x[4]; ld4bf(p1 + j * 256 + F.lane * 4, x); ss += x[0] * x[0] + x[1] * x[1] + x[2] * x[2] + x[3] * x[3]; }
        ss = wave_sum(ss); const float rstd_q = rsqrtf(ss * (1.f / 768.f) + EPS);
        float s2 = 0.f;
        { float x[8]; ld8bf(p1 + 768 + F.lane * 8, x);
#pragma unroll
          for (int i = 0; i < 8; ++i) s2 += x[i] * x[i]; }
        s2 = wave_sum(s2); const float rstd_kv = rsqrtf(s2 * (1.f / 512.f) + EPS);
        float kro[4]; ld4bf(p1 + 1280 + q16 * 4, kro);
#pragma unroll
        for (int ps = 0; ps < 2; ++ps) { const int h = ps * 4 + grp; const bf16_t* src = QA + (size_t)t * 1536 + h * 192;
            float xn[8], xr[4]; ld8bf(src + q16 * 8, xn); ld4bf(src + 128 + q16 * 4, xr);
            float sq = 0.f;
#pragma unroll
            for (int i = 0; i < 8; ++i) { xn[i] *= rstd_q; sq += xn[i] * xn[i]; }
#pragma unroll
            for (int i = 0; i < 4; ++i) { xr[i] *= rstd_q; sq += xr[i] * xr[i]; }
            sq = grp16_sum(sq); const float r = rsqrtf(sq * (1.f / 192.f) + EPS);
            const float rq = r * (0.07216878364870322f * LOG2E);
#pragma unroll
            for (int i = 0; i < 8; ++i) xn[i] *= rq * gq_n[i];
#pragma unroll
            for (int i = 0; i < 4; ++i) xr[i] *= rq * gq_r[i];
            if (latent) rope4(xr, q16, row, col, t16);
            bf16_t* dst = Qm + ((size_t)t * 8 + h) * 192; st8bf(dst + q16 * 8, xn); st4bf(dst + 128 + q16 * 4, xr); }
#pragma unroll
        for (int ps = 0; ps < 2; ++ps) { const int h = ps * 4 + grp; const bf16_t* src = KV + (size_t)t * 2048 + h * 256;
            float xn[8], xr[4], xv[8]; ld8bf(src + q16 * 8, xn); ld8bf(src + 128 + q16 * 8, xv);
            float sq = 0.f;
#pragma unroll
            for (int i = 0; i < 8; ++i) { xn[i] *= rstd_kv; xv[i] *= rstd_kv; sq += xn[i] * xn[i]; }
#pragma unroll
            for (int i = 0; i < 4; ++i) { xr[i] = kro[i]; sq += xr[i] * xr[i]; }
            sq = grp16_sum(sq); const float r = rsqrtf(sq * (1.f / 192.f) + EPS);
#pragma unroll
            for (int i = 0; i < 8; ++i) xn[i] *= r * gk_n[i];
#pragma unroll
            for (int i = 0; i < 4; ++i) xr[i] *= r * gk_r[i];
            if (latent) rope4(xr, q16, row, col, t16);
            bf16_t* dst = Km + ((size_t)kr * 8 + h) * 192; st8bf(dst + q16 * 8, xn); st4bf(dst + 128 + q16 * 4, xr);
            st8bf(Vm + ((size_t)kr * 8 + h) * 128 + q16 * 8, xv); }
#pragma unroll
        for (int ps = 0; ps < 4; ++ps) { const int hm = ps * 4 + grp;
            float x[4]; ld4bf(p1 + 1344 + hm * 64 + q16 * 4, x);
            float sq = grp16_sum(x[0] * x[0] + x[1] * x[1] + x[2] * x[2] + x[3] * x[3]); float r = rsqrtf(sq * (1.f / 64.f) + EPS);
#pragma unroll
            for (int i = 0; i < 4; ++i) x[i] *= r * (0.125f * LOG2E) * gqd[i];
            if (latent) rope4(x, q16, row, col, t16);
            st4bf(Qd + ((size_t)t * 16 + hm) * 64 + q16 * 4, x);
            ld4bf(p1 + 2368 + hm * 64 + q16 * 4, x);
            sq = grp16_sum(x[0] * x[0] + x[1] * x[1] + x[2] * x[2] + x[3] * x[3]); r = rsqrtf(sq * (1.f / 64.f) + EPS);
#pragma unroll
            for (int i = 0; i < 4; ++i) x[i] *= r * gkd[i];
            if (latent) rope4(x, q16, row, col, t16);
            st4bf(Kd + ((size_t)kr * 16 + hm) * 64 + q16 * 4, x); }
#pragma unroll
        for (int j = 0; j < 2; ++j) *(u32x4*)(Vd + (size_t)kr * 1024 + j * 512 + F.lane * 8) = *(const u32x4*)(p1 + 3392 + j * 512 + F.lane * 8);
    }
}
__device__ __forceinline__ void qkv_odd_phase(const Ctx& F, CParams& P, int e) {
    const bf16_t* P1 = (const bf16_t*)(F.ws + WS_P1);
    bf16_t* Qc = (bf16_t*)(F.ws + WS_Q1); bf16_t* Kc = (bf16_t*)(F.ws + WS_K1); bf16_t* Vc = (bf16_t*)(F.ws + WS_V1);
    const float* t32 = (const float*)(F.ws + WS_TAB32);
    const int q16 = F.lane & 15, grp = F.lane >> 4;
    float gq[8], gk[8];
#pragma unroll
    for (int i = 0; i < 8; ++i) { gq[i] = P.g_qn_c[e * 128 + q16 * 8 + i]; gk[i] = P.g_kn_c[e * 128 + q16 * 8 + i]; }
    for (int t = F.vcu * 8 + F.wid; t < TT; t += F.G * 8) {
        const bool latent = t < TL; const int s = t & (SEQ - 1), row = s >> 6, col = s & 63; const int kr = krow_of(t);
        const bf16_t* p1 = P1 + (size_t)t * C_IN;
#pragma unroll
        for (int ps = 0; ps < 5; ++ps) {
            const bool isq = ps < 4; const int h = isq ? ps * 4 + grp : grp;
            float x[8]; ld8bf(p1 + (isq ? 0 : 2048) + h * 128 + q16 * 8, x);
            float sq = 0.f;
#pragma unroll
            for (int i = 0; i < 8; ++i) sq += x[i] * x[i];
            sq = grp16_sum(sq); const float r = rsqrtf(sq * (1.f / 128.f) + EPS);
#pragma unroll
            for (int i = 0; i < 8; ++i) x[i] *= r * (isq ? gq[i] * (0.08838834764831845f * LOG2E) : gk[i]);
            if (latent) rope8(x, q16, row, col, t32);
            st8bf(isq ? Qc + ((size_t)t * 16 + h) * 128 + q16 * 8 : Kc + ((size_t)kr * 4 + h) * 128 + q16 * 8, x); }
        *(u32x4*)(Vc + (size_t)kr * 512 + F.lane * 8) = *(const u32x4*)(p1 + 2560 + F.lane * 8);
    }
}

template <int DQK, int SDEPTH, int ldo, int NH, int NKVH, int NVH>
__device__ __forceinline__ void attn_phase(const Ctx& F, const bf16_t* Qbuf, const bf16_t* Kbuf, const bf16_t* Vbuf, bf16_t* OF, int ocol0, bool with_ctx, const float bound  ) {
    const bool nomax = bound < 60.f;
    const float negMC = 0.f;
    constexpr int kv_div = NH / NKVH, v_div = NH / NVH;
    const int n_lat = NH * NB * 32, n_tot = n_lat + (with_ctx ? NH * NB : 0);
    constexpr int ldq = NH * DQK, ldk = NKVH * DQK, ldv = NVH * 128;
    for (int u = F.vcu; u < n_tot; u += F.G) {
        int b, h, qrow0, kstart, seq;
        if (u < n_lat) { const int bh = u >> 5, qb = u & 31; b = bh / NH; h = bh % NH; qrow0 = b * SEQ + qb * 256; kstart = b * KPB; seq = KPB; }
        else { const int bh = u - n_lat; b = bh / NH; h = bh % NH; qrow0 = TL + b * CTXL; kstart = b * KPB + SEQ; seq = CTXL; }
        const bf16_t* Qp = Qbuf + ((size_t)qrow0 * NH + h) * DQK;
        const bf16_t* Kp = Kbuf + ((size_t)kstart * NKVH + h / kv_div) * DQK;
        const bf16_t* Vp = Vbuf + ((size_t)kstart * NVH + h / v_div) * 128;
        bf16_t* Op = OF + (size_t)qrow0 * ldo + ocol0 + h * 128;
        if constexpr (SDEPTH == 0) att::attn_body_simple<DQK, (DQK == 192 ? MLA_QL : 0), ldq, ldk, ldv, ldo>(Qp, Kp, Vp, Op, seq, F.lds, F.wid);
        else { if (nomax) att::attn_body<DQK, SDEPTH, (DQK == 192 ? MLA_QL : (DQK == 128 ? GQA_QL : 0)), true, ldq, ldk, ldv, ldo>(Qp, Kp, Vp, Op, seq, F.lds, F.wid, negMC);
               else att::attn_body_simple<DQK, 0, ldq, ldk, ldv, ldo>(Qp, Kp, Vp, Op, seq, F.lds, F.wid); }
    }
}

__device__ __forceinline__ void merge_even_phase(const Ctx& F, CParams& P, int e, int layer, int m_rows) {
    const bf16_t* OD = (const bf16_t*)(F.ws + WS_OF); bf16_t* AO = (bf16_t*)(F.ws + WS_AO);
    const float lam = ((const float*)(F.ws + WS_LAM))[e];
    const float lam_init = 0.8f - 0.6f * expf(-0.3f * (float)layer);
    const int q16 = F.lane & 15, grp = F.lane >> 4;
    float gs[8];
#pragma unroll
    for (int i = 0; i < 8; ++i) gs[i] = P.g_sub_b[e * 128 + q16 * 8 + i] * (1.f - lam_init);
    for (int t = F.vcu * 8 + F.wid; t < m_rows; t += F.G * 8) {
        const bf16_t* od = OD + (size_t)t * DM; bf16_t* ao = AO + (size_t)t * DM + 1024;
#pragma unroll
        for (int ps = 0; ps < 2; ++ps) { const int h = ps * 4 + grp;
            float o0[8], o1[8], d[8]; ld8bf(od + (2 * h) * 128 + q16 * 8, o0); ld8bf(od + (2 * h + 1) * 128 + q16 * 8, o1);
            float sq = 0.f;
#pragma unroll
            for (int i = 0; i < 8; ++i) { d[i] = o0[i] - lam * o1[i]; sq += d[i] * d[i]; }
            sq = grp16_sum(sq); const float r = rsqrtf(sq * (1.f / 128.f) + EPS);
#pragma unroll
            for (int i = 0; i < 8; ++i) d[i] *= r * gs[i];
            st8bf(ao + h * 128 + q16 * 8, d); }
    }
}

__device__ __forceinline__ void wave_lds_fence() { asm volatile("s_waitcnt lgkmcnt(0)" ::: "memory"); __builtin_amdgcn_wave_barrier(); asm volatile("" ::: "memory"); }
__device__ __forceinline__ unsigned fkey(float f) { const unsigned b = __float_as_uint(f); return b ^ ((unsigned)((int)b >> 31) | 0x80000000u); }
__device__ __forceinline__ float funkey(unsigned k) { return __uint_as_float((k & 0x80000000u) ? (k ^ 0x80000000u) : ~k); }
__device__ __forceinline__ unsigned umed3(unsigned a, unsigned b, unsigned c) { unsigned r; asm("v_med3_u32 %0, %1, %2, %3" : "=v"(r) : "v"(a), "v"(b), "v"(c)); return r; }
__device__ __forceinline__ void kins16(unsigned (&L)[16], unsigned k) {
#pragma unroll
    for (int p = 15; p >= 1; --p) L[p] = umed3(L[p - 1], L[p], k);
    L[0] = L[0] > k ? L[0] : k;
}
__device__ __forceinline__ void scan_set(unsigned (&L)[16], const bf16_t* qbase  , const bf16_t* kbase  , float* buf, int lane) {
    const int r32 = lane & 31, hi = lane >> 5;
#pragma unroll
    for (int p = 0; p < 16; ++p) L[p] = 0u;
    bf16x8 a0[8], a1[8];
    { const bf16_t* ap = qbase + (size_t)r32 * DM + hi * 8;
#pragma unroll
      for (int ks = 0; ks < 8; ++ks) { a0[ks] = *(const bf16x8*)(ap + ks * 16); a1[ks] = *(const bf16x8*)(ap + (size_t)32 * DM + ks * 16); } }
#pragma unroll 1
    for (int kb = 0; kb < 4; ++kb) {
        f32x16 acc0 = {}, acc1 = {};
        { const bf16_t* bp = kbase + (size_t)(kb * 32 + r32) * 128 + hi * 8;
          bf16x8 b[8];
#pragma unroll
          for (int ks = 0; ks < 8; ++ks) b[ks] = *(const bf16x8*)(bp + ks * 16);
#pragma unroll
          for (int ks = 0; ks < 8; ++ks) { acc0 = __builtin_amdgcn_mfma_f32_32x32x16_bf16(a0[ks], b[ks], acc0, 0, 0, 0); acc1 = __builtin_amdgcn_mfma_f32_32x32x16_bf16(a1[ks], b[ks], acc1, 0, 0, 0); } }
        wave_lds_fence();
#pragma unroll
        for (int r = 0; r < 16; ++r) { const int rowi = att::crow(r, hi); buf[rowi * 33 + r32] = acc0[r]; buf[(32 + rowi) * 33 + r32] = acc1[r]; }
        wave_lds_fence();
        const unsigned tb = 127u - (unsigned)(kb * 32);
#pragma unroll 8
        for (int k = 0; k < 32; ++k) kins16(L, (fkey(buf[lane * 33 + k]) & ~127u) | (tb - (unsigned)k));
    }
}
__device__ __forceinline__ void peer_select_phase(const Ctx& F, int layer, int m_rows) {
    const bf16_t* PQ = (const bf16_t*)(F.ws + WS_PQ); const bf16_t* SK = (const bf16_t*)(F.ws + WS_SUBK) + (size_t)layer * 8 * 2 * 128 * 128;
    int* PIDX = (int*)(F.ws + WS_PIDX); float* PG = (float*)(F.ws + WS_PG);
    float* buf = (float*)F.lds + F.wid * (64 * 33);
    const int lane = F.lane;
    const int nunits = (m_rows / 64) * 8;
    for (int u = F.vcu * 8 + F.wid; u < nunits; u += F.G * 8) {
        const int tile = u >> 3, h = u & 7, t0 = tile * 64;
        unsigned Ka[16], Kb[16];
        scan_set(Ka, PQ + (size_t)t0 * DM + h * 256, SK + (size_t)(h * 2) * 128 * 128, buf, lane);
        scan_set(Kb, PQ + (size_t)t0 * DM + h * 256 + 128, SK + (size_t)(h * 2 + 1) * 128 * 128, buf, lane);
        wave_lds_fence();
        float la[16], lb[16];
#pragma unroll
        for (int p = 0; p < 16; ++p) { la[p] = funkey(Ka[p] & ~127u); lb[p] = funkey(Kb[p] & ~127u);
            buf[lane * 33 + p] = __int_as_float(127 - (int)(Ka[p] & 127u)); buf[lane * 33 + 16 + p] = __int_as_float(127 - (int)(Kb[p] & 127u)); }
        wave_lds_fence();
        unsigned Kc[16];
#pragma unroll
        for (int p = 0; p < 16; ++p) Kc[p] = 0u;
#pragma unroll
        for (int r1 = 0; r1 < 16; ++r1)
#pragma unroll
            for (int r2 = 0; r2 < 16; ++r2) if ((r1 + 1) * (r2 + 1) <= 16) kins16(Kc, (fkey(la[r1] + lb[r2]) & ~255u) | (unsigned)(255 - (16 * r1 + r2)));
        float bv[16], sm = 0.f; unsigned idx[16];
#pragma unroll
        for (int p = 0; p < 16; ++p) { const int code = 255 - (int)(Kc[p] & 255u); bv[p] = funkey(Kc[p] & ~255u);
            idx[p] = (unsigned)(__float_as_int(buf[lane * 33 + (code >> 4)]) * 128 + __float_as_int(buf[lane * 33 + 16 + (code & 15)])); }
        const float bmax = bv[0];
#pragma unroll
        for (int p = 0; p < 16; ++p) { bv[p] = __expf(bv[p] - bmax); sm += bv[p]; }
        const float inv = 1.f / sm;
        const size_t o = ((size_t)(t0 + lane) * 8 + h) * 16;
#pragma unroll
        for (int q = 0; q < 4; ++q) { *(f32x4*)(PG + o + q * 4) = (f32x4){bv[q * 4] * inv, bv[q * 4 + 1] * inv, bv[q * 4 + 2] * inv, bv[q * 4 + 3] * inv};
            *(u32x4*)(PIDX + o + q * 4) = (u32x4){idx[q * 4], idx[q * 4 + 1], idx[q * 4 + 2], idx[q * 4 + 3]}; }
    }
}

__device__ __forceinline__ float gelu_tanh(float a) { const float u = 0.7978845608028654f * (a + 0.044715f * a * a * a); const float t = 1.f - 2.f / (1.f + __expf(2.f * u)); return 0.5f * a * (1.f + t); }
struct Row6 { u32x2 r[3]; };
__device__ __forceinline__ void ld_row6(Row6& R, const unsigned char* tab, int e, int lane) {
    const u32x2* rp = (const u32x2*)(tab + (size_t)e * EROW + (unsigned)lane * 24u);
    R.r[0] = rp[0]; R.r[1] = rp[1]; R.r[2] = rp[2];
}
__device__ __forceinline__ v32f dq_row6(const Row6& R, float dep) { unsigned r0 = R.r[0].x; asm volatile("" : "+v"(r0) : "v"(dep));
    const v6u w = {r0, R.r[0].y, R.r[1].x, R.r[1].y, R.r[2].x, R.r[2].y}; return __builtin_amdgcn_cvt_scalef32_pk32_f32_fp6(w, 1.0f); }
__device__ __forceinline__ float dot_row6(const Row6& R, const float (&h)[32], float& chain) {
    const v32f f = dq_row6(R, chain);
    float s0 = 0.f, s1 = 0.f, s2 = 0.f, s3 = 0.f;
#pragma unroll
    for (int i = 0; i < 8; ++i) { s0 = fmaf(f[i * 4 + 0], h[i * 4 + 0], s0); s1 = fmaf(f[i * 4 + 1], h[i * 4 + 1], s1); s2 = fmaf(f[i * 4 + 2], h[i * 4 + 2], s2); s3 = fmaf(f[i * 4 + 3], h[i * 4 + 3], s3); }
    const float s = (s0 + s1) + (s2 + s3);
    chain = s;
    return s;
}
__device__ __forceinline__ void fma_row6(float (&out)[32], const Row6& R, float w) {
    const v32f f = dq_row6(R, out[0]);
#pragma unroll
    for (int i = 0; i < 32; ++i) out[i] = fmaf(w, f[i], out[i]);
}
__device__ __forceinline__ float reduce4(float s0, float s1, float s2, float s3, int lane) {
    const bool hi = (lane & 32) != 0, b4 = (lane & 16) != 0;
    const float r0 = xor32_partner(hi ? s0 : s2, lane), r1 = xor32_partner(hi ? s1 : s3, lane);
    const float a0 = (hi ? s2 : s0) + r0, a1 = (hi ? s3 : s1) + r1;
    const float r = swz_xor<16>(b4 ? a0 : a1);
    float b = (b4 ? a1 : a0) + r;
    b += swz_xor<8>(b); b += swz_xor<4>(b); b += swz_xor<2>(b); b += swz_xor<1>(b);
    return b;
}
__device__ __forceinline__ float rl_f(float v, int l) { return __uint_as_float(__builtin_amdgcn_readlane(__float_as_uint(v), l)); }
__device__ __forceinline__ void wr_lane(float& dst, float val_uniform, int lane_uniform, int lane) { asm volatile("" : "+s"(lane_uniform)); dst = (lane == lane_uniform) ? val_uniform : dst; }
__device__ __forceinline__ void peer_expert_phase(const Ctx& F, CParams& P, int layer, int m_rows, bool last, bool dry) {
    const unsigned char* EU = F.ws + WS_EU + (size_t)layer * NEXP * EROW; const unsigned char* EV = F.ws + WS_EV + (size_t)layer * NEXP * EROW;
    const float* SU = (const float*)(F.ws + WS_SU) + (size_t)layer * NEXP; const float* SV = (const float*)(F.ws + WS_SV) + (size_t)layer * NEXP;
    const bf16_t* H = (const bf16_t*)(F.ws + WS_H); float* X = (float*)(F.ws + WS_X);
    const int* PIDX = (const int*)(F.ws + WS_PIDX); const float* PG = (const float*)(F.ws + WS_PG);
    const float* mod = (const float*)(F.ws + WS_MOD) + (size_t)layer * 3 * 12288;
    const int lane = F.lane;
    const int t0 = F.vcu * 8 + F.wid, tstride = F.G * 8;
    if (t0 >= m_rows) return;
    int id0 = PIDX[(size_t)t0 * 128 + lane], id1 = PIDX[(size_t)t0 * 128 + 64 + lane];
    u32x4 hp4[4]; float gk0, gk1;
    { const u32x4* hp = (const u32x4*)(H + (size_t)t0 * DM + (unsigned)lane * 32u);
#pragma unroll
      for (int j = 0; j < 4; ++j) hp4[j] = hp[j]; }
    gk0 = PG[(size_t)t0 * 128 + lane]; gk1 = PG[(size_t)t0 * 128 + 64 + lane];
    Row6 A[4], B[4];
#pragma unroll
    for (int q = 0; q < 4; ++q) ld_row6(A[q], EU, __builtin_amdgcn_readlane(id0, q), lane);
    for (int t = t0; t < m_rows; t += tstride) {
        const int tn = t + tstride; const int tq = tn < m_rows ? tn : t;
        float hf[32];
#pragma unroll
        for (int j = 0; j < 4; ++j)
#pragma unroll
            for (int q = 0; q < 4; ++q) { hf[j * 8 + q * 2] = bf_lo(hp4[j][q]); hf[j * 8 + q * 2 + 1] = bf_hi(hp4[j][q]); }
        const float cgk0 = gk0, cgk1 = gk1;
        const float su0 = SU[id0], sv0 = SV[id0], su1 = SU[id1], sv1 = SV[id1];
        const int nid0 = PIDX[(size_t)tq * 128 + lane], nid1 = PIDX[(size_t)tq * 128 + 64 + lane];
        { const u32x4* hp = (const u32x4*)(H + (size_t)tq * DM + (unsigned)lane * 32u);
#pragma unroll
          for (int j = 0; j < 4; ++j) hp4[j] = hp[j]; }
        gk0 = PG[(size_t)tq * 128 + lane]; gk1 = PG[(size_t)tq * 128 + 64 + lane];
        float wv0 = 0.f, wv1 = 0.f;
        float out[32];
#pragma unroll
        for (int i = 0; i < 32; ++i) out[i] = 0.f;
#pragma unroll
        for (int seg = 0; seg < 4; ++seg) {
            const int idc = (seg & 1) ? id1 : id0;
            const int idn = (seg == 0) ? id1 : (seg == 1 ? id0 : (seg == 2 ? id1 : nid0));
            const unsigned char* tabc = seg < 2 ? EU : EV; const unsigned char* tabn = (seg == 0 || seg == 3) ? EU : EV;
            const float wr = (seg & 1) ? wv1 : wv0;
            float acc = 0.f, chain = 0.f;
#pragma unroll 1
            for (int k = 0; k < 64; k += 8) {
#pragma unroll
                for (int q = 0; q < 4; ++q) ld_row6(B[q], tabc, __builtin_amdgcn_readlane(idc, k + 4 + q), lane);
                if (seg < 2) { const float d0 = dot_row6(A[0], hf, chain), d1 = dot_row6(A[1], hf, chain), d2 = dot_row6(A[2], hf, chain), d3 = dot_row6(A[3], hf, chain); const float b = reduce4(d0, d1, d2, d3, lane);
#pragma unroll
                    for (int q = 0; q < 4; ++q) wr_lane(acc, rl_f(b, 16 * q), k + q, lane); }
                else {
#pragma unroll
                    for (int q = 0; q < 4; ++q) fma_row6(out, A[q], rl_f(wr, k + q)); }
                { const bool nx = k + 8 >= 64;
#pragma unroll
                  for (int q = 0; q < 4; ++q) { const int ec = __builtin_amdgcn_readlane(idc, (k + 8 + q) & 63), en = __builtin_amdgcn_readlane(idn, q);
                      ld_row6(A[q], nx ? tabn : tabc, nx ? en : ec, lane); } }
                if (seg < 2) { const float d0 = dot_row6(B[0], hf, chain), d1 = dot_row6(B[1], hf, chain), d2 = dot_row6(B[2], hf, chain), d3 = dot_row6(B[3], hf, chain); const float b = reduce4(d0, d1, d2, d3, lane);
#pragma unroll
                    for (int q = 0; q < 4; ++q) wr_lane(acc, rl_f(b, 16 * q), k + 4 + q, lane); }
                else {
#pragma unroll
                    for (int q = 0; q < 4; ++q) fma_row6(out, B[q], rl_f(wr, k + 4 + q)); }
            }
            if (seg == 0) wv0 = cgk0 * gelu_tanh(acc * su0) * sv0;
            if (seg == 1) wv1 = cgk1 * gelu_tanh(acc * su1) * sv1;
        }
        id0 = nid0; id1 = nid1;
        const int vs = vsel_of_row(t);
        const float* gate = mod + (size_t)vs * 12288 + 5 * DM;
        float* xr = X + (size_t)t * DM; float* dst = dry ? (float*)(F.ws + WS_OF) + (size_t)t * DM : (last ? P.out + (size_t)t * DM : xr);
        float ssq = 0.f;
        const unsigned lo32 = (unsigned)lane * 32u;
#pragma unroll
        for (int q = 0; q < 8; ++q) { const unsigned c = lo32 + q * 4; const f32x4 xo = *(const f32x4*)(xr + c), g = *(const f32x4*)(gate + c);
            f32x4 y; y[0] = xo[0] + g[0] * out[q * 4 + 0]; y[1] = xo[1] + g[1] * out[q * 4 + 1]; y[2] = xo[2] + g[2] * out[q * 4 + 2]; y[3] = xo[3] + g[3] * out[q * 4 + 3];
            *(f32x4*)(dst + c) = y;
            out[q * 4 + 0] = y[0]; out[q * 4 + 1] = y[1]; out[q * 4 + 2] = y[2]; out[q * 4 + 3] = y[3];
            ssq += y[0] * y[0] + y[1] * y[1] + y[2] * y[2] + y[3] * y[3]; }
        if (!last && !dry) {
            const float rstd = rsqrtf(wave_sum(ssq) * (1.f / DM) + EPS);
            const float* gn = P.g_norm1 + (size_t)(layer + 1) * DM;
            const float* shf = mod + (size_t)3 * 12288 + (size_t)vs * 12288; const float* scl = shf + DM;
            bf16_t* hrow = (bf16_t*)(F.ws + WS_H) + (size_t)t * DM;
#pragma unroll
            for (int j = 0; j < 4; ++j) { u32x4 w;
#pragma unroll
                for (int q = 0; q < 2; ++q) { const unsigned c = lo32 + j * 8 + q * 4; const f32x4 g = *(const f32x4*)(gn + c), sc = *(const f32x4*)(scl + c), sh = *(const f32x4*)(shf + c);
                    float y[4];
#pragma unroll
                    for (int e2 = 0; e2 < 4; ++e2) y[e2] = (out[j * 8 + q * 4 + e2] * rstd * g[e2]) * (1.f + sc[e2]) + sh[e2];
                    w[q * 2] = cvt_pk_bf16(y[0], y[1]); w[q * 2 + 1] = cvt_pk_bf16(y[2], y[3]); }
                *(u32x4*)(hrow + lo32 + j * 8) = w; }
        }
    }
}

constexpr int N_PHASES = 1 + 2 * 11 + 2 * 9 - 3;
__global__ void __launch_bounds__(512, 2) mk_fwd(Params Pval) {
    extern __shared__ __attribute__((aligned(16))) unsigned char lds_raw[];
    LAS unsigned char* ldsl = (LAS unsigned char*)lds_raw;
    volatile LAS unsigned* misc = (volatile LAS unsigned*)(ldsl + LDS_MISC);
    if (threadIdx.x < 16) misc[threadIdx.x] = 0u;
    __syncthreads();
    XcdBarrier bar = xcd_barrier_post((unsigned*)(Pval.ws + WS_CTL) + 1024, misc);
    const int wid0 = __builtin_amdgcn_readfirstlane((int)threadIdx.x >> 6);
    const int lo = Pval.ph_lo, hi = Pval.ph_hi; int ph = 0;
#define MKCTX() Ctx F; { const int lane_ = fresh_lane(); int wid_ = wid0; asm volatile("" : "+s"(wid_)); const int tid_ = wid_ * 64 + lane_; F.tid = tid_; F.lane = lane_; F.wid = wid_; \
        int G_ = gridDim.x, bx_ = blockIdx.x; asm volatile("" : "+s"(G_), "+s"(bx_)); F.G = G_; F.vcu = (G_ % 8 == 0) ? (bx_ % 8) * (G_ / 8) + bx_ / 8 : bx_; F.bx = bx_; } \
        unsigned long long kp_ = (unsigned long long)__builtin_amdgcn_kernarg_segment_ptr(); asm volatile("" : "+s"(kp_)); CParams& P = *(CParams*)kp_; \
        F.ws = P.ws; F.lds = (char*)lds_raw; unsigned char* ws = F.ws; (void)ws; \
        bf16_t* Hb = (bf16_t*)(ws + WS_H); bf16_t* P1 = (bf16_t*)(ws + WS_P1); float* X = (float*)(ws + WS_X); const float* mod = (const float*)(ws + WS_MOD); (void)Hb; (void)P1; (void)X; (void)mod;
#define PHASE(cls, ...) do { if (ph >= lo && ph < hi) { if constexpr ((PH_MASK >> (cls)) & 1u) { \
        if constexpr ((PH_DOUBLE >> (cls)) & 1u) { const bool dry = true; (void)dry; MKCTX(); __VA_ARGS__; __syncthreads(); } \
        { const bool dry = false; (void)dry; MKCTX(); __VA_ARGS__; } } if (ph + 1 < hi) { int w0_ = wid0; asm volatile("" : "+s"(w0_)); xcd_barrier(bar, w0_ == 0 && fresh_lane() == 0); } } ++ph; } while (0)

    PHASE(0, prologue_phase(F, P));
#pragma unroll 1
    for (int layer = 0; layer < DEPTH; ++layer) {
        const int e = layer >> 1; const bool even = (layer & 1) == 0, lastl = layer == DEPTH - 1;
        const int m_post = lastl ? TL : TT;
        if (layer == 0) PHASE(1, norm_phase(F, P, layer, 0, TT));
        PHASE(2, { const bf16_t* W = even ? (const bf16_t*)(ws + WS_WINAB) + (size_t)e * AB_INP * DM : (const bf16_t*)(ws + WS_WINC) + (size_t)e * C_IN * DM;
                const int N = even ? AB_INP : C_IN;
                pg8::Gemm g{Hb, W, TT, N, DM, DM}; pg8::StaticOrder S; S.init(TT, N, F.G, F.bx);
                pg8::EpiBf16 E{P1, N};
                pg8::gemm_phase<pg8::EpiBf16, pg8::StaticOrder>(ldsl, g, S, E, F.wid); });
        if (even) {
            PHASE(3, { { pg8::Gemm g{P1, (const bf16_t*)(ws + WS_WUQ) + (size_t)e * 1536 * 768, TT, 1536, 768, AB_INP}; pg8::StaticOrder S; S.init(TT, 1536, F.G, F.bx);
                      pg8::EpiBf16 E{(bf16_t*)(ws + WS_QA), 1536};
                      pg8::gemm_phase<pg8::EpiBf16, pg8::StaticOrder>(ldsl, g, S, E, F.wid); }
                    { pg8::Gemm g{P1 + 768, (const bf16_t*)(ws + WS_WUKV) + (size_t)e * 2048 * 512, TT, 2048, 512, AB_INP}; pg8::StaticOrder S; S.init(TT, 2048, F.G, F.bx);
                      pg8::EpiBf16 E{(bf16_t*)(ws + WS_KV), 2048};
                      pg8::gemm_phase<pg8::EpiBf16, pg8::StaticOrder>(ldsl, g, S, E, F.wid); } });
            PHASE(4, qkv_even_phase(F, P, e));
            PHASE(5, { if constexpr (ATT_DBL & 1) attn_phase<192, MLA_SD, 2048, 8, 8, 8>(F, (const bf16_t*)(ws + WS_Q1), (const bf16_t*)(ws + WS_K1), (const bf16_t*)(ws + WS_V1), (bf16_t*)(ws + WS_AO), 0, !lastl, ((const float*)(ws + WS_LAM))[4 + layer * 2]);
                    if constexpr (ATT_DBL & 2) attn_phase<64, 2, 2048, 16, 16, 8>(F, (const bf16_t*)(ws + WS_Q2), (const bf16_t*)(ws + WS_K2), (const bf16_t*)(ws + WS_V2), (bf16_t*)(ws + WS_OF), 0, !lastl, ((const float*)(ws + WS_LAM))[4 + layer * 2 + 1]);
                    if constexpr (ATT_SEL & 1) attn_phase<192, MLA_SD, 2048, 8, 8, 8>(F, (const bf16_t*)(ws + WS_Q1), (const bf16_t*)(ws + WS_K1), (const bf16_t*)(ws + WS_V1), (bf16_t*)(ws + WS_AO), 0, !lastl, ((const float*)(ws + WS_LAM))[4 + layer * 2]);
                    if constexpr (ATT_SEL & 2) attn_phase<64, 2, 2048, 16, 16, 8>(F, (const bf16_t*)(ws + WS_Q2), (const bf16_t*)(ws + WS_K2), (const bf16_t*)(ws + WS_V2), (bf16_t*)(ws + WS_OF), 0, !lastl, ((const float*)(ws + WS_LAM))[4 + layer * 2 + 1]); });
            PHASE(6, merge_even_phase(F, P, e, layer, m_post));
        } else {
            PHASE(7, qkv_odd_phase(F, P, e));
            PHASE(8, attn_phase<128, GQA_SD, 2048, 16, 4, 4>(F, (const bf16_t*)(ws + WS_Q1), (const bf16_t*)(ws + WS_K1), (const bf16_t*)(ws + WS_V1), (bf16_t*)(ws + WS_AO), 0, !lastl, ((const float*)(ws + WS_LAM))[4 + layer * 2]));
        }
        PHASE(10, { const bf16_t* W = even ? (const bf16_t*)(ws + WS_WOUTAB) + (size_t)e * DM * DM : (const bf16_t*)(ws + WS_WOUTC) + (size_t)e * DM * DM;
                pg8::Gemm g{(const bf16_t*)(ws + WS_AO), W, m_post, DM, DM, DM}; pg8::StaticOrder S; S.init(m_post, DM, F.G, F.bx);
                pg8::EpiResid E{X, mod + (size_t)layer * 3 * 12288, 2};
                pg8::gemm_phase<pg8::EpiResid, pg8::StaticOrder>(ldsl, g, S, E, F.wid); });
        PHASE(1, norm_phase(F, P, layer, 1, m_post));
        PHASE(11, { pg8::Gemm g{Hb, (const bf16_t*)(ws + WS_WPQ) + (size_t)layer * DM * DM, m_post, DM, DM, DM}; pg8::StaticOrder S; S.init(m_post, DM, F.G, F.bx);
                pg8::EpiBf16 E{(bf16_t*)(ws + WS_PQ), DM};
                pg8::gemm_phase<pg8::EpiBf16, pg8::StaticOrder>(ldsl, g, S, E, F.wid); });
        PHASE(12, peer_select_phase(F, layer, m_post));
        PHASE(13, peer_expert_phase(F, P, layer, m_post, lastl, dry));
    }
#undef PHASE
}

extern "C" void kernel_launch(void* const* d_in, const int* in_sizes, int n_in, void* d_out, int out_size, void* d_ws, size_t ws_size, hipStream_t stream) {
    static int grid = 0;
    if (grid == 0) {
        if (n_in != 28 || ws_size < WS_END) { fprintf(stderr, "kernel_launch: expected 28 inputs and >= %zu bytes of workspace, got %d / %zu\n", (size_t)WS_END, n_in, ws_size); grid = -1; return; }
        int dev = 0, cus = 0, per_cu = 0;
        if (hipGetDevice(&dev) != hipSuccess || hipDeviceGetAttribute(&cus, hipDeviceAttributeMultiprocessorCount, dev) != hipSuccess) { grid = -1; return; }
        if (hipFuncSetAttribute((const void*)mk_fwd, hipFuncAttributeMaxDynamicSharedMemorySize, LDS_BYTES) != hipSuccess) { fprintf(stderr, "kernel_launch: hipFuncSetAttribute failed\n"); grid = -1; return; }
        if (hipOccupancyMaxActiveBlocksPerMultiprocessor(&per_cu, (const void*)mk_fwd, 512, LDS_BYTES) != hipSuccess || per_cu < 1) fprintf(stderr, "kernel_launch: occupancy query says %d\n", per_cu);
        (void)hipGetLastError();
        grid = cus;
    }
    if (grid < 0) return;
    (void)hipMemsetAsync((char*)d_ws + WS_CTL, 0, CTL_BYTES, stream);
    Params p{};
    const float** pf = (const float**)&p;
    for (int i = 0; i < 28; ++i) pf[i] = (const float*)d_in[i];
    p.out = (float*)d_out; p.ws = (unsigned char*)d_ws;
#if MK_PER_PHASE_LAUNCH
    for (int i = 0; i < N_PHASES; ++i) { p.ph_lo = i; p.ph_hi = i + 1; hipLaunchKernelGGL(mk_fwd, dim3(grid), dim3(512), LDS_BYTES, stream, p); }
#else
    p.ph_lo = 0; p.ph_hi = N_PHASES;
    hipLaunchKernelGGL(mk_fwd, dim3(grid), dim3(512), LDS_BYTES, stream, p);
#endif
    const hipError_t le = hipPeekAtLastError();
    if (le != hipSuccess) fprintf(stderr, "kernel_launch: launch failed: %s\n", hipGetErrorName(le));
}
```

Measured before the change: 13.07 ms.

## Overlap context-row GEMMs and PEER selection with expert phase via flag sync

Moves the context-token rows of the odd-layer input projection, output projection, norm and PEER query GEMM out of their grid-wide phases. Dedicated workgroups now handle them inside later phases (QKV-odd and PEER expert), coordinated by atomic counters, so they overlap with latent-row work. The GEMM epilogue writes V directly to its attention buffer, which removes the separate copy. The residual epilogue reads the layer-0 inputs directly, and the norm and QKV loops prefetch the next row's data. These changes aim to shrink barrier-bound tail phases but add spin-wait synchronisation complexity and deadlock risk.

```diff
diff --git a/kernel.hip b/kernel.hip
--- a/kernel.hip
+++ b/kernel.hip
@@ -213,6 +213,12 @@
     __device__ __forceinline__ void a_ready(const Unit&) const {}
     __device__ __forceinline__ void done(const Unit&) const {}
 };
+struct OneUnit {
+    int pm, pn;
+    __device__ bool next(int i, Unit& u) const { if (i != 0) return false; u.pm = pm; u.pn = pn; return true; }
+    __device__ __forceinline__ void a_ready(const Unit&) const {}
+    __device__ __forceinline__ void done(const Unit&) const {}
+};
 struct EpiBf16 {
     static constexpr bool PERM = true;
     bf16_t* O; int ldc;
@@ -228,9 +234,28 @@
                     *(u32x4*)(rowp + bj * HALF) = w; } }
     }
 };
+struct EpiBf16V {
+    static constexpr bool PERM = true;
+    bf16_t* O; int ldc; bf16_t* V; int vpn0, vld;
+    __device__ __forceinline__ void operator()(const f32x4 (&acc)[2][2][4][2], const Unit& u, int wr, int wc, int fr, int fq) const {
+        const int row0 = u.pm * BM + wr * 64 + fr; const int col0 = u.pn * BM + wc * 32 + 8 * fq;
+        const bool tov = u.pn >= vpn0;
+        const long delta = u.pm < 32 ? 0 : (u.pm < 64 ? KPB - SEQ : (u.pm == 64 ? SEQ - TL : KPB + SEQ - TL - CTXL));
+        bf16_t* base = tov ? V + delta * vld - (long)vpn0 * BM : O; const int ld = tov ? vld : ldc;
+#pragma unroll
+        for (int ai = 0; ai < 2; ++ai)
+#pragma unroll
+            for (int m = 0; m < 4; ++m) { bf16_t* rowp = base + (size_t)(row0 + ai * HALF + m * 16) * ld + col0;
+#pragma unroll
+                for (int bj = 0; bj < 2; ++bj) { const f32x4 v0 = acc[ai][bj][m][0], v1 = acc[ai][bj][m][1];
+                    u32x4 w; w.x = cvt_pk_bf16(v0[0], v0[1]); w.y = cvt_pk_bf16(v0[2], v0[3]); w.z = cvt_pk_bf16(v1[0], v1[1]); w.w = cvt_pk_bf16(v1[2], v1[3]);
+                    *(u32x4*)(rowp + bj * HALF) = w; } }
+    }
+};
 struct EpiResid {
     static constexpr bool PERM = false;
     float* X; const float* modl; int chunk;
+    const float* Rlat; const float* Rctx;
     __device__ __forceinline__ void operator()(const f32x4 (&acc)[2][2][4][2], const Unit& u, int wr, int wc, int fr, int fq) const {
         const int row0 = u.pm * BM + wr * 64 + fr, col0 = u.pn * BM + wc * 32 + 4 * fq;
         const int vs = u.pm < 32 ? 0 : (u.pm < 64 ? 1 : 2);
@@ -241,13 +266,21 @@
 #pragma unroll
             for (int n = 0; n < 2; ++n) gv[bj][n] = *(const f32x4*)(gate + bj * HALF + n * 16);
 #pragma unroll
-        for (int ai = 0; ai < 2; ++ai)
-#pragma unroll
-            for (int m = 0; m < 4; ++m) { float* rowp = X + (size_t)(row0 + ai * HALF + m * 16) * DM + col0;
+        for (int ai = 0; ai < 2; ++ai) {
+            f32x4 xo[4][2][2];
+#pragma unroll
+            for (int m = 0; m < 4; ++m) { const int row = row0 + ai * HALF + m * 16;
+                const float* srcp = (vs < 2 ? Rlat + (size_t)row * DM : Rctx + (size_t)(row - TL) * DM) + col0;
 #pragma unroll
                 for (int bj = 0; bj < 2; ++bj)
 #pragma unroll
-                    for (int n = 0; n < 2; ++n) { float* p = rowp + bj * HALF + n * 16; const f32x4 xo = *(const f32x4*)p; *(f32x4*)p = xo + gv[bj][n] * acc[ai][bj][m][n]; } }
+                    for (int n = 0; n < 2; ++n) xo[m][bj][n] = *(const f32x4*)(srcp + bj * HALF + n * 16); }
+#pragma unroll
+            for (int m = 0; m < 4; ++m) { const int row = row0 + ai * HALF + m * 16; float* rowp = X + (size_t)row * DM + col0;
+#pragma unroll
+                for (int bj = 0; bj < 2; ++bj)
+#pragma unroll
+                    for (int n = 0; n < 2; ++n) *(f32x4*)(rowp + bj * HALF + n * 16) = xo[m][bj][n] + gv[bj][n] * acc[ai][bj][m][n]; } }
     }
 };
 
@@ -622,7 +655,7 @@
     unsigned char* ws; char* lds;
 };
 
-__device__ __forceinline__ void tconv(const Ctx& F, const float* src, bf16_t* dst, const float* gain, int nmat, int K, int N, int Npad) {
+__device__ __forceinline__ void tconv(const Ctx& F, const float* src, bf16_t* dst, const float* gain, int nmat, int K, int N, int Npad, int pad_at = 1 << 30, int pad_len = 0) {
     float* tile = (float*)(F.lds + 32768);
     const int ntn = Npad / 64, ntk = K / 64, per = ntn * ntk, total = per * nmat;
     for (int it = F.vcu; it < total; it += F.G) {
@@ -632,7 +665,8 @@
         { const int r = F.tid >> 4, c4 = (F.tid & 15) * 4;
 #pragma unroll
           for (int i = 0; i < 2; ++i) { const int rr = r + i * 32; f32x4 v = (f32x4){0.f, 0.f, 0.f, 0.f};
-              if (n0 + c4 < N) v = *(const f32x4*)(s + (size_t)(k0 + rr) * N + n0 + c4);
+              const int sn0 = n0 < pad_at ? n0 : n0 - pad_len;
+              if (sn0 + c4 < N && !(n0 >= pad_at && n0 < pad_at + pad_len)) v = *(const f32x4*)(s + (size_t)(k0 + rr) * N + sn0 + c4);
               tile[rr * 65 + c4 + 0] = v[0]; tile[rr * 65 + c4 + 1] = v[1]; tile[rr * 65 + c4 + 2] = v[2]; tile[rr * 65 + c4 + 3] = v[3]; } }
         __syncthreads();
         { const int n = F.tid >> 3, kc = (F.tid & 7) * 8; float v[8];
@@ -740,7 +774,7 @@
             const float lam_init = 0.8f - 0.6f * expf(-0.3f * (float)(2 * F.wid));
             if (F.lane == 0) ((float*)(ws + WS_LAM))[F.wid] = expf(d1) - expf(d2) + lam_init; }
     }
-    tconv(F, P.w_in_ab, (bf16_t*)(ws + WS_WINAB), nullptr, 2, DM, AB_IN, AB_INP);
+    tconv(F, P.w_in_ab, (bf16_t*)(ws + WS_WINAB), nullptr, 2, DM, AB_IN, AB_INP, 3392, AB_INP - AB_IN);
     tconv(F, P.w_uq, (bf16_t*)(ws + WS_WUQ), P.g_cq, 2, 768, 1536, 1536);
     tconv(F, P.w_ukv, (bf16_t*)(ws + WS_WUKV), P.g_ckv, 2, 512, 2048, 2048);
     tconv(F, P.w_out_ab, (bf16_t*)(ws + WS_WOUTAB), nullptr, 2, DM, DM, DM);
@@ -752,31 +786,44 @@
     cvt_rows_fp6(F, P.expert_v, ws + WS_EV, (float*)(ws + WS_SV), 4 * NEXP);
 }
 
-__device__ __forceinline__ void norm_phase(const Ctx& F, CParams& P, int layer, int which  , int m_rows) {
+__device__ __forceinline__ void norm_rows(const Ctx& F, CParams& P, int layer, int which  , int t_first, int t_end, int t_stride) {
     float* X = (float*)(F.ws + WS_X); bf16_t* H = (bf16_t*)(F.ws + WS_H);
     const float* mod = (const float*)(F.ws + WS_MOD) + (size_t)layer * 3 * 12288;
     const float* gn = (which ? P.g_norm2 : P.g_norm1) + (size_t)layer * DM;
     const bool from_in = (layer == 0 && which == 0);
-    for (int t = F.vcu * 8 + F.wid; t < m_rows; t += F.G * 8) {
+    const int lane = fresh_lane();
+    if (t_first >= t_end) return;
+    f32x4 g[8];
+#pragma unroll
+    for (int j = 0; j < 8; ++j) g[j] = *(const f32x4*)(gn + j * 256 + lane * 4);
+    auto srcrow = [&](int t) { return from_in ? (t < TL ? P.x + (size_t)t * DM : P.ctx + (size_t)(t - TL) * DM) : X + (size_t)t * DM; };
+    f32x4 vn[8];
+    { const float* src = srcrow(t_first);
+#pragma unroll
+      for (int j = 0; j < 8; ++j) vn[j] = *(const f32x4*)(src + j * 256 + lane * 4); }
+    for (int t = t_first; t < t_end; t += t_stride) {
         const int vs = vsel_of_row(t);
-        const float* src = from_in ? (t < TL ? P.x + (size_t)t * DM : P.ctx + (size_t)(t - TL) * DM) : X + (size_t)t * DM;
         const float* shf = mod + (size_t)vs * 12288 + (which ? 3 : 0) * DM; const float* scl = shf + DM;
-        f32x4 v[8]; float ss = 0.f;
-#pragma unroll
-        for (int j = 0; j < 8; ++j) { v[j] = *(const f32x4*)(src + j * 256 + F.lane * 4); ss += v[j][0] * v[j][0] + v[j][1] * v[j][1] + v[j][2] * v[j][2] + v[j][3] * v[j][3]; }
+        f32x4 v[8], sc[8], sh[8]; float ss = 0.f;
+#pragma unroll
+        for (int j = 0; j < 8; ++j) { v[j] = vn[j]; sc[j] = *(const f32x4*)(scl + j * 256 + lane * 4); sh[j] = *(const f32x4*)(shf + j * 256 + lane * 4); }
+        { const int tn = t + t_stride; const float* src = srcrow(tn < t_end ? tn : t);
+#pragma unroll
+          for (int j = 0; j < 8; ++j) vn[j] = *(const f32x4*)(src + j * 256 + lane * 4); }
+#pragma unroll
+        for (int j = 0; j < 8; ++j) ss += v[j][0] * v[j][0] + v[j][1] * v[j][1] + v[j][2] * v[j][2] + v[j][3] * v[j][3];
         ss = wave_sum(ss);
         const float rstd = rsqrtf(ss * (1.f / DM) + EPS);
 #pragma unroll
-        for (int j = 0; j < 8; ++j) { const int c = j * 256 + F.lane * 4;
-            if (from_in) *(f32x4*)(X + (size_t)t * DM + c) = v[j];
-            const f32x4 g = *(const f32x4*)(gn + c), sc = *(const f32x4*)(scl + c), sh = *(const f32x4*)(shf + c);
+        for (int j = 0; j < 8; ++j) { const int c = j * 256 + lane * 4;
             f32x4 y;
 #pragma unroll
-            for (int e = 0; e < 4; ++e) y[e] = (v[j][e] * rstd * g[e]) * (1.f + sc[e]) + sh[e];
+            for (int e = 0; e < 4; ++e) y[e] = (v[j][e] * rstd * g[j][e]) * (1.f + sc[j][e]) + sh[j][e];
             u32x2 w; w.x = cvt_pk_bf16(y[0], y[1]); w.y = cvt_pk_bf16(y[2], y[3]);
             *(u32x2*)(H + (size_t)t * DM + c) = w; }
     }
 }
+__device__ __forceinline__ void norm_phase(const Ctx& F, CParams& P, int layer, int which, int m_rows) { norm_rows(F, P, layer, which, F.vcu * 8 + F.wid, m_rows, F.G * 8); }
 
 __device__ __forceinline__ float grp16_sum(float v) { v += swz_xor<8>(v); v += swz_xor<4>(v); v += swz_xor<2>(v); v += swz_xor<1>(v); return v; }
 __device__ __forceinline__ void rope4(float (&x)[4], int q16, int row, int col, const float* t16) {
@@ -813,22 +860,43 @@
     for (int i = 0; i < 8; ++i) { gq_n[i] = gqa[q16 * 8 + i]; gk_n[i] = gka[q16 * 8 + i]; }
 #pragma unroll
     for (int i = 0; i < 4; ++i) { gq_r[i] = gqa[128 + q16 * 4 + i]; gk_r[i] = gka[128 + q16 * 4 + i]; gqd[i] = gqb[q16 * 4 + i]; gkd[i] = gkb[q16 * 4 + i]; }
-    for (int t = F.vcu * 8 + F.wid; t < TT; t += F.G * 8) {
+    struct Raw { u32x2 cq[3]; u32x4 ckv; u32x2 kro; u32x4 qn[2]; u32x2 qr[2]; u32x4 kn[2], kv[2]; u32x2 dq[4], dk[4]; f32x4 rc0, rc1; };
+    auto load_raw = [&](int t, Raw& R) {
+        const bf16_t* p1 = P1 + (size_t)t * AB_INP;
+        { const int s_ = t & (SEQ - 1), pos_ = (q16 >> 3) ? (s_ & 63) : (s_ >> 6); const float* tp = t16 + (pos_ * 16 + (q16 & 3) * 4) * 2; R.rc0 = *(const f32x4*)tp; R.rc1 = *(const f32x4*)(tp + 4); }
+#pragma unroll
+        for (int j = 0; j < 3; ++j) R.cq[j] = *(const u32x2*)(p1 + j * 256 + F.lane * 4);
+        R.ckv = *(const u32x4*)(p1 + 768 + F.lane * 8);
+        R.kro = *(const u32x2*)(p1 + 1280 + q16 * 4);
+#pragma unroll
+        for (int ps = 0; ps < 2; ++ps) { const int h = ps * 4 + grp; const bf16_t* src = QA + (size_t)t * 1536 + h * 192;
+            R.qn[ps] = *(const u32x4*)(src + q16 * 8); R.qr[ps] = *(const u32x2*)(src + 128 + q16 * 4);
+            const bf16_t* sk = KV + (size_t)t * 2048 + h * 256; R.kn[ps] = *(const u32x4*)(sk + q16 * 8); R.kv[ps] = *(const u32x4*)(sk + 128 + q16 * 8); }
+#pragma unroll
+        for (int ps = 0; ps < 4; ++ps) { const int hm = ps * 4 + grp; R.dq[ps] = *(const u32x2*)(p1 + 1344 + hm * 64 + q16 * 4); R.dk[ps] = *(const u32x2*)(p1 + 2368 + hm * 64 + q16 * 4); }
+    };
+#define UNP8(W, X) do { X[0] = bf_lo(W.x); X[1] = bf_hi(W.x); X[2] = bf_lo(W.y); X[3] = bf_hi(W.y); X[4] = bf_lo(W.z); X[5] = bf_hi(W.z); X[6] = bf_lo(W.w); X[7] = bf_hi(W.w); } while (0)
+#define UNP4(W, X) do { X[0] = bf_lo(W.x); X[1] = bf_hi(W.x); X[2] = bf_lo(W.y); X[3] = bf_hi(W.y); } while (0)
+    const int tfirst = F.vcu * 8 + F.wid, tstr = F.G * 8;
+    Raw R; if (tfirst < TT) load_raw(tfirst, R);
+    for (int t = tfirst; t < TT; t += tstr) {
         const bool latent = t < TL; const int s = t & (SEQ - 1), row = s >> 6, col = s & 63; const int kr = krow_of(t);
-        const bf16_t* p1 = P1 + (size_t)t * AB_INP;
+        Raw C = R; { const int tn = t + tstr; load_raw(tn < TT ? tn : t, R); }
+        const float rcs[4] = {C.rc0[0], C.rc0[2], C.rc1[0], C.rc1[2]}, rsn[4] = {C.rc0[1], C.rc0[3], C.rc1[1], C.rc1[3]}; const bool rfirst = (q16 & 7) < 4;
+#define ROPE4V(X) do { _Pragma("unroll") for (int e_ = 0; e_ < 4; ++e_) { const float p_ = swz_xor<4>(X[e_]); X[e_] = rfirst ? X[e_] * rcs[e_] - p_ * rsn[e_] : p_ * rsn[e_] + X[e_] * rcs[e_]; } } while (0)
         float ss = 0.f;
 #pragma unroll
-        for (int j = 0; j < 3; ++j) { float x[4]; ld4bf(p1 + j * 256 + F.lane * 4, x); ss += x[0] * x[0] + x[1] * x[1] + x[2] * x[2] + x[3] * x[3]; }
+        for (int j = 0; j < 3; ++j) { float x[4]; UNP4(C.cq[j], x); ss += x[0] * x[0] + x[1] * x[1] + x[2] * x[2] + x[3] * x[3]; }
         ss = wave_sum(ss); const float rstd_q = rsqrtf(ss * (1.f / 768.f) + EPS);
         float s2 = 0.f;
-        { float x[8]; ld8bf(p1 + 768 + F.lane * 8, x);
+        { float x[8]; UNP8(C.ckv, x);
 #pragma unroll
           for (int i = 0; i < 8; ++i) s2 += x[i] * x[i]; }
         s2 = wave_sum(s2); const float rstd_kv = rsqrtf(s2 * (1.f / 512.f) + EPS);
-        float kro[4]; ld4bf(p1 + 1280 + q16 * 4, kro);
-#pragma unroll
-        for (int ps = 0; ps < 2; ++ps) { const int h = ps * 4 + grp; const bf16_t* src = QA + (size_t)t * 1536 + h * 192;
-            float xn[8], xr[4]; ld8bf(src + q16 * 8, xn); ld4bf(src + 128 + q16 * 4, xr);
+        float kro[4]; UNP4(C.kro, kro);
+#pragma unroll
+        for (int ps = 0; ps < 2; ++ps) { const int h = ps * 4 + grp;
+            float xn[8], xr[4]; UNP8(C.qn[ps], xn); UNP4(C.qr[ps], xr);
             float sq = 0.f;
 #pragma unroll
             for (int i = 0; i < 8; ++i) { xn[i] *= rstd_q; sq += xn[i] * xn[i]; }
@@ -840,11 +908,11 @@
             for (int i = 0; i < 8; ++i) xn[i] *= rq * gq_n[i];
 #pragma unroll
             for (int i = 0; i < 4; ++i) xr[i] *= rq * gq_r[i];
-            if (latent) rope4(xr, q16, row, col, t16);
+            if (latent) ROPE4V(xr);
             bf16_t* dst = Qm + ((size_t)t * 8 + h) * 192; st8bf(dst + q16 * 8, xn); st4bf(dst + 128 + q16 * 4, xr); }
 #pragma unroll
-        for (int ps = 0; ps < 2; ++ps) { const int h = ps * 4 + grp; const bf16_t* src = KV + (size_t)t * 2048 + h * 256;
-            float xn[8], xr[4], xv[8]; ld8bf(src + q16 * 8, xn); ld8bf(src + 128 + q16 * 8, xv);
+        for (int ps = 0; ps < 2; ++ps) { const int h = ps * 4 + grp;
+            float xn[8], xr[4], xv[8]; UNP8(C.kn[ps], xn); UNP8(C.kv[ps], xv);
             float sq = 0.f;
 #pragma unroll
             for (int i = 0; i < 8; ++i) { xn[i] *= rstd_kv; xv[i] *= rstd_kv; sq += xn[i] * xn[i]; }
@@ -855,51 +923,68 @@
             for (int i = 0; i < 8; ++i) xn[i] *= r * gk_n[i];
 #pragma unroll
             for (int i = 0; i < 4; ++i) xr[i] *= r * gk_r[i];
-            if (latent) rope4(xr, q16, row, col, t16);
+            if (latent) ROPE4V(xr);
             bf16_t* dst = Km + ((size_t)kr * 8 + h) * 192; st8bf(dst + q16 * 8, xn); st4bf(dst + 128 + q16 * 4, xr);
             st8bf(Vm + ((size_t)kr * 8 + h) * 128 + q16 * 8, xv); }
 #pragma unroll
         for (int ps = 0; ps < 4; ++ps) { const int hm = ps * 4 + grp;
-            float x[4]; ld4bf(p1 + 1344 + hm * 64 + q16 * 4, x);
+            float x[4]; UNP4(C.dq[ps], x);
             float sq = grp16_sum(x[0] * x[0] + x[1] * x[1] + x[2] * x[2] + x[3] * x[3]); float r = rsqrtf(sq * (1.f / 64.f) + EPS);
 #pragma unroll
             for (int i = 0; i < 4; ++i) x[i] *= r * (0.125f * LOG2E) * gqd[i];
-            if (latent) rope4(x, q16, row, col, t16);
+            if (latent) ROPE4V(x);
             st4bf(Qd + ((size_t)t * 16 + hm) * 64 + q16 * 4, x);
-            ld4bf(p1 + 2368 + hm * 64 + q16 * 4, x);
+            UNP4(C.dk[ps], x);
             sq = grp16_sum(x[0] * x[0] + x[1] * x[1] + x[2] * x[2] + x[3] * x[3]); r = rsqrtf(sq * (1.f / 64.f) + EPS);
 #pragma unroll
             for (int i = 0; i < 4; ++i) x[i] *= r * gkd[i];
-            if (latent) rope4(x, q16, row, col, t16);
+            if (latent) ROPE4V(x);
             st4bf(Kd + ((size_t)kr * 16 + hm) * 64 + q16 * 4, x); }
-#pragma unroll
-        for (int j = 0; j < 2; ++j) *(u32x4*)(Vd + (size_t)kr * 1024 + j * 512 + F.lane * 8) = *(const u32x4*)(p1 + 3392 + j * 512 + F.lane * 8);
-    }
-}
-__device__ __forceinline__ void qkv_odd_phase(const Ctx& F, CParams& P, int e) {
+    }
+#undef UNP8
+#undef UNP4
+#undef ROPE4V
+}
+__device__ __forceinline__ void qkv_odd_rows(const Ctx& F, CParams& P, int e, int t_first, int t_end, int t_stride) {
     const bf16_t* P1 = (const bf16_t*)(F.ws + WS_P1);
     bf16_t* Qc = (bf16_t*)(F.ws + WS_Q1); bf16_t* Kc = (bf16_t*)(F.ws + WS_K1); bf16_t* Vc = (bf16_t*)(F.ws + WS_V1);
     const float* t32 = (const float*)(F.ws + WS_TAB32);
-    const int q16 = F.lane & 15, grp = F.lane >> 4;
+    const int lane = fresh_lane();
+    const int q16 = lane & 15, grp = lane >> 4;
     float gq[8], gk[8];
 #pragma unroll
     for (int i = 0; i < 8; ++i) { gq[i] = P.g_qn_c[e * 128 + q16 * 8 + i]; gk[i] = P.g_kn_c[e * 128 + q16 * 8 + i]; }
-    for (int t = F.vcu * 8 + F.wid; t < TT; t += F.G * 8) {
-        const bool latent = t < TL; const int s = t & (SEQ - 1), row = s >> 6, col = s & 63; const int kr = krow_of(t);
+    if (t_first >= t_end) return;
+    struct Raw { u32x4 x[5]; f32x4 rc[4]; };
+    auto load_raw = [&](int t, Raw& R) {
         const bf16_t* p1 = P1 + (size_t)t * C_IN;
+#pragma unroll
+        for (int ps = 0; ps < 5; ++ps) { const bool isq = ps < 4; const int h = isq ? ps * 4 + grp : grp; R.x[ps] = *(const u32x4*)(p1 + (isq ? 0 : 2048) + h * 128 + q16 * 8); }
+        const int s_ = t & (SEQ - 1), pos_ = (q16 >> 3) ? (s_ & 63) : (s_ >> 6); const float* tp = t32 + (pos_ * 32 + (q16 & 3) * 8) * 2;
+#pragma unroll
+        for (int q = 0; q < 4; ++q) R.rc[q] = *(const f32x4*)(tp + q * 4);
+    };
+    Raw R; load_raw(t_first, R);
+    for (int t = t_first; t < t_end; t += t_stride) {
+        const bool latent = t < TL; const int kr = krow_of(t);
+        Raw C = R; { const int tn = t + t_stride; load_raw(tn < t_end ? tn : t, R); }
+        const bool rfirst = (q16 & 7) < 4;
 #pragma unroll
         for (int ps = 0; ps < 5; ++ps) {
             const bool isq = ps < 4; const int h = isq ? ps * 4 + grp : grp;
-            float x[8]; ld8bf(p1 + (isq ? 0 : 2048) + h * 128 + q16 * 8, x);
+            float x[8]; { const u32x4 w = C.x[ps]; x[0] = bf_lo(w.x); x[1] = bf_hi(w.x); x[2] = bf_lo(w.y); x[3] = bf_hi(w.y); x[4] = bf_lo(w.z); x[5] = bf_hi(w.z); x[6] = bf_lo(w.w); x[7] = bf_hi(w.w); }
             float sq = 0.f;
 #pragma unroll
             for (int i = 0; i < 8; ++i) sq += x[i] * x[i];
             sq = grp16_sum(sq); const float r = rsqrtf(sq * (1.f / 128.f) + EPS);
 #pragma unroll
             for (int i = 0; i < 8; ++i) x[i] *= r * (isq ? gq[i] * (0.08838834764831845f * LOG2E) : gk[i]);
-            if (latent) rope8(x, q16, row, col, t32);
+            if (latent) {
+#pragma unroll
+                for (int q = 0; q < 4; ++q)
+#pragma unroll
+                    for (int s2 = 0; s2 < 2; ++s2) { const int e = q * 2 + s2; const float cs = C.rc[q][s2 * 2], sn = C.rc[q][s2 * 2 + 1]; const float p = swz_xor<4>(x[e]); x[e] = rfirst ? x[e] * cs - p * sn : p * sn + x[e] * cs; } }
             st8bf(isq ? Qc + ((size_t)t * 16 + h) * 128 + q16 * 8 : Kc + ((size_t)kr * 4 + h) * 128 + q16 * 8, x); }
-        *(u32x4*)(Vc + (size_t)kr * 512 + F.lane * 8) = *(const u32x4*)(p1 + 2560 + F.lane * 8);
     }
 }
 
@@ -982,13 +1067,12 @@
         for (int k = 0; k < 32; ++k) kins16(L, (fkey(buf[lane * 33 + k]) & ~127u) | (tb - (unsigned)k));
     }
 }
-__device__ __forceinline__ void peer_select_phase(const Ctx& F, int layer, int m_rows) {
+__device__ __forceinline__ void peer_select_unit(const Ctx& F, int layer, int u) {
     const bf16_t* PQ = (const bf16_t*)(F.ws + WS_PQ); const bf16_t* SK = (const bf16_t*)(F.ws + WS_SUBK) + (size_t)layer * 8 * 2 * 128 * 128;
     int* PIDX = (int*)(F.ws + WS_PIDX); float* PG = (float*)(F.ws + WS_PG);
     float* buf = (float*)F.lds + F.wid * (64 * 33);
-    const int lane = F.lane;
-    const int nunits = (m_rows / 64) * 8;
-    for (int u = F.vcu * 8 + F.wid; u < nunits; u += F.G * 8) {
+    const int lane = fresh_lane();
+    {
         const int tile = u >> 3, h = u & 7, t0 = tile * 64;
         unsigned Ka[16], Kb[16];
         scan_set(Ka, PQ + (size_t)t0 * DM + h * 256, SK + (size_t)(h * 2) * 128 * 128, buf, lane);
@@ -1020,6 +1104,12 @@
             *(u32x4*)(PIDX + o + q * 4) = (u32x4){idx[q * 4], idx[q * 4 + 1], idx[q * 4 + 2], idx[q * 4 + 3]}; }
     }
 }
+__device__ __forceinline__ bool ctx_sel_hidden(const Ctx& F) { return F.G == 256; }
+__device__ __forceinline__ void peer_select_phase(const Ctx& F, int layer, int m_rows) {
+    const int nunits = ((ctx_sel_hidden(F) ? TL : m_rows) / 64) * 8;
+#pragma unroll 1
+    for (int u = F.vcu * 8 + F.wid; u < nunits; u += F.G * 8) peer_select_unit(F, layer, u);
+}
 
 __device__ __forceinline__ float gelu_tanh(float a) { const float u = 0.7978845608028654f * (a + 0.044715f * a * a * a); const float t = 1.f - 2.f / (1.f + __expf(2.f * u)); return 0.5f * a * (1.f + t); }
 struct Row6 { u32x2 r[3]; };
@@ -1031,10 +1121,12 @@
     const v6u w = {r0, R.r[0].y, R.r[1].x, R.r[1].y, R.r[2].x, R.r[2].y}; return __builtin_amdgcn_cvt_scalef32_pk32_f32_fp6(w, 1.0f); }
 __device__ __forceinline__ float dot_row6(const Row6& R, const float (&h)[32], float& chain) {
     const v32f f = dq_row6(R, chain);
-    float s0 = 0.f, s1 = 0.f, s2 = 0.f, s3 = 0.f;
-#pragma unroll
-    for (int i = 0; i < 8; ++i) { s0 = fmaf(f[i * 4 + 0], h[i * 4 + 0], s0); s1 = fmaf(f[i * 4 + 1], h[i * 4 + 1], s1); s2 = fmaf(f[i * 4 + 2], h[i * 4 + 2], s2); s3 = fmaf(f[i * 4 + 3], h[i * 4 + 3], s3); }
-    const float s = (s0 + s1) + (s2 + s3);
+    typedef float f2_t __attribute__((ext_vector_type(2)));
+    f2_t a = {0.f, 0.f}, b = {0.f, 0.f};
+#pragma unroll
+    for (int i = 0; i < 8; ++i) { a = __builtin_elementwise_fma((f2_t){f[i * 4 + 0], f[i * 4 + 1]}, (f2_t){h[i * 4 + 0], h[i * 4 + 1]}, a);
+                                  b = __builtin_elementwise_fma((f2_t){f[i * 4 + 2], f[i * 4 + 3]}, (f2_t){h[i * 4 + 2], h[i * 4 + 3]}, b); }
+    const float s = (a[0] + a[1]) + (b[0] + b[1]);
     chain = s;
     return s;
 }
@@ -1054,14 +1146,15 @@
 }
 __device__ __forceinline__ float rl_f(float v, int l) { return __uint_as_float(__builtin_amdgcn_readlane(__float_as_uint(v), l)); }
 __device__ __forceinline__ void wr_lane(float& dst, float val_uniform, int lane_uniform, int lane) { asm volatile("" : "+s"(lane_uniform)); dst = (lane == lane_uniform) ? val_uniform : dst; }
-__device__ __forceinline__ void peer_expert_phase(const Ctx& F, CParams& P, int layer, int m_rows, bool last, bool dry) {
+__device__ __forceinline__ void peer_expert_tokens(const Ctx& F, CParams& P, int layer, int m_rows_all, bool last, bool dry, bool hide, unsigned* selflag, int k_lo, int k_hi) {
     const unsigned char* EU = F.ws + WS_EU + (size_t)layer * NEXP * EROW; const unsigned char* EV = F.ws + WS_EV + (size_t)layer * NEXP * EROW;
     const float* SU = (const float*)(F.ws + WS_SU) + (size_t)layer * NEXP; const float* SV = (const float*)(F.ws + WS_SV) + (size_t)layer * NEXP;
     const bf16_t* H = (const bf16_t*)(F.ws + WS_H); float* X = (float*)(F.ws + WS_X);
     const int* PIDX = (const int*)(F.ws + WS_PIDX); const float* PG = (const float*)(F.ws + WS_PG);
     const float* mod = (const float*)(F.ws + WS_MOD) + (size_t)layer * 3 * 12288;
-    const int lane = F.lane;
-    const int t0 = F.vcu * 8 + F.wid, tstride = F.G * 8;
+    const int lane = fresh_lane();
+    const int tstride = F.G * 8, t0 = F.vcu * 8 + F.wid + k_lo * tstride;
+    const int m_hi = F.vcu * 8 + F.wid + k_hi * tstride, m_rows = m_hi < m_rows_all ? m_hi : m_rows_all;
     if (t0 >= m_rows) return;
     int id0 = PIDX[(size_t)t0 * 128 + lane], id1 = PIDX[(size_t)t0 * 128 + 64 + lane];
     u32x4 hp4[4]; float gk0, gk1;
@@ -1081,11 +1174,17 @@
             for (int q = 0; q < 4; ++q) { hf[j * 8 + q * 2] = bf_lo(hp4[j][q]); hf[j * 8 + q * 2 + 1] = bf_hi(hp4[j][q]); }
         const float cgk0 = gk0, cgk1 = gk1;
         const float su0 = SU[id0], sv0 = SV[id0], su1 = SU[id1], sv1 = SV[id1];
-        const int nid0 = PIDX[(size_t)tq * 128 + lane], nid1 = PIDX[(size_t)tq * 128 + 64 + lane];
+        int nid0, nid1; float ngk0, ngk1;
+        if (hide && tq >= TL) {
+            { unsigned sp = 0u; while (xb_ld(selflag) < (unsigned)((TT - TL) / 64 * 8)) { __builtin_amdgcn_s_sleep(1); if (++sp > XB_SPIN_CAP) break; } }
+            __builtin_amdgcn_fence(__ATOMIC_ACQUIRE, "agent");
+            nid0 = __hip_atomic_load(PIDX + (size_t)tq * 128 + lane, __ATOMIC_RELAXED, __HIP_MEMORY_SCOPE_AGENT); nid1 = __hip_atomic_load(PIDX + (size_t)tq * 128 + 64 + lane, __ATOMIC_RELAXED, __HIP_MEMORY_SCOPE_AGENT);
+            ngk0 = __int_as_float(__hip_atomic_load((const int*)PG + (size_t)tq * 128 + lane, __ATOMIC_RELAXED, __HIP_MEMORY_SCOPE_AGENT)); ngk1 = __int_as_float(__hip_atomic_load((const int*)PG + (size_t)tq * 128 + 64 + lane, __ATOMIC_RELAXED, __HIP_MEMORY_SCOPE_AGENT));
+        } else { nid0 = PIDX[(size_t)tq * 128 + lane]; nid1 = PIDX[(size_t)tq * 128 + 64 + lane]; ngk0 = PG[(size_t)tq * 128 + lane]; ngk1 = PG[(size_t)tq * 128 + 64 + lane]; }
         { const u32x4* hp = (const u32x4*)(H + (size_t)tq * DM + (unsigned)lane * 32u);
 #pragma unroll
           for (int j = 0; j < 4; ++j) hp4[j] = hp[j]; }
-        gk0 = PG[(size_t)tq * 128 + lane]; gk1 = PG[(size_t)tq * 128 + 64 + lane];
+        gk0 = ngk0; gk1 = ngk1;
         float wv0 = 0.f, wv1 = 0.f;
         float out[32];
 #pragma unroll
@@ -1127,28 +1226,97 @@
         float* xr = X + (size_t)t * DM; float* dst = dry ? (float*)(F.ws + WS_OF) + (size_t)t * DM : (last ? P.out + (size_t)t * DM : xr);
         float ssq = 0.f;
         const unsigned lo32 = (unsigned)lane * 32u;
-#pragma unroll
-        for (int q = 0; q < 8; ++q) { const unsigned c = lo32 + q * 4; const f32x4 xo = *(const f32x4*)(xr + c), g = *(const f32x4*)(gate + c);
-            f32x4 y; y[0] = xo[0] + g[0] * out[q * 4 + 0]; y[1] = xo[1] + g[1] * out[q * 4 + 1]; y[2] = xo[2] + g[2] * out[q * 4 + 2]; y[3] = xo[3] + g[3] * out[q * 4 + 3];
+        { f32x4 xo[8], gg[8];
+#pragma unroll
+          for (int q = 0; q < 8; ++q) { const unsigned c = lo32 + q * 4; xo[q] = *(const f32x4*)(xr + c); gg[q] = *(const f32x4*)(gate + c); }
+#pragma unroll
+          for (int q = 0; q < 8; ++q) { const unsigned c = lo32 + q * 4;
+            f32x4 y; y[0] = xo[q][0] + gg[q][0] * out[q * 4 + 0]; y[1] = xo[q][1] + gg[q][1] * out[q * 4 + 1]; y[2] = xo[q][2] + gg[q][2] * out[q * 4 + 2]; y[3] = xo[q][3] + gg[q][3] * out[q * 4 + 3];
             *(f32x4*)(dst + c) = y;
             out[q * 4 + 0] = y[0]; out[q * 4 + 1] = y[1]; out[q * 4 + 2] = y[2]; out[q * 4 + 3] = y[3];
-            ssq += y[0] * y[0] + y[1] * y[1] + y[2] * y[2] + y[3] * y[3]; }
+            ssq += y[0] * y[0] + y[1] * y[1] + y[2] * y[2] + y[3] * y[3]; } }
         if (!last && !dry) {
             const float rstd = rsqrtf(wave_sum(ssq) * (1.f / DM) + EPS);
             const float* gn = P.g_norm1 + (size_t)(layer + 1) * DM;
             const float* shf = mod + (size_t)3 * 12288 + (size_t)vs * 12288; const float* scl = shf + DM;
             bf16_t* hrow = (bf16_t*)(F.ws + WS_H) + (size_t)t * DM;
 #pragma unroll
-            for (int j = 0; j < 4; ++j) { u32x4 w;
-#pragma unroll
-                for (int q = 0; q < 2; ++q) { const unsigned c = lo32 + j * 8 + q * 4; const f32x4 g = *(const f32x4*)(gn + c), sc = *(const f32x4*)(scl + c), sh = *(const f32x4*)(shf + c);
-                    float y[4];
-#pragma unroll
-                    for (int e2 = 0; e2 < 4; ++e2) y[e2] = (out[j * 8 + q * 4 + e2] * rstd * g[e2]) * (1.f + sc[e2]) + sh[e2];
-                    w[q * 2] = cvt_pk_bf16(y[0], y[1]); w[q * 2 + 1] = cvt_pk_bf16(y[2], y[3]); }
-                *(u32x4*)(hrow + lo32 + j * 8) = w; }
+            for (int jh = 0; jh < 2; ++jh) { f32x4 g8[4], sc8[4], sh8[4];
+#pragma unroll
+                for (int i = 0; i < 4; ++i) { const unsigned c = lo32 + jh * 16 + i * 4; g8[i] = *(const f32x4*)(gn + c); sc8[i] = *(const f32x4*)(scl + c); sh8[i] = *(const f32x4*)(shf + c); }
+#pragma unroll
+                for (int jj = 0; jj < 2; ++jj) { const int j = jh * 2 + jj; u32x4 w;
+#pragma unroll
+                    for (int q = 0; q < 2; ++q) { const f32x4 g = g8[jj * 2 + q], sc = sc8[jj * 2 + q], sh = sh8[jj * 2 + q];
+                        float y[4];
+#pragma unroll
+                        for (int e2 = 0; e2 < 4; ++e2) y[e2] = (out[j * 8 + q * 4 + e2] * rstd * g[e2]) * (1.f + sc[e2]) + sh[e2];
+                        w[q * 2] = cvt_pk_bf16(y[0], y[1]); w[q * 2 + 1] = cvt_pk_bf16(y[2], y[3]); }
+                    *(u32x4*)(hrow + lo32 + j * 8) = w; } }
         }
     }
+}
+
+__device__ __forceinline__ void ctl_wait(unsigned* c, unsigned want) { unsigned sp = 0u; while (xb_ld(c) < want) { __builtin_amdgcn_s_sleep(1); if (++sp > XB_SPIN_CAP) break; } }
+__device__ __forceinline__ void peer_expert_phase(const Ctx& F, CParams& P, int layer, int m_rows, bool last, bool dry, LAS unsigned char* ldsl, const bf16_t* Wout) {
+    const bool hide = ctx_sel_hidden(F) && m_rows > TL && !dry;
+    unsigned* ctl = (unsigned*)(F.ws + WS_CTL) + 8192 + layer * 512;
+    unsigned* selflag = ctl;
+    int role = 0, ri = 0;
+    if (hide && F.vcu >= 64) { const int d = F.vcu - 64;
+        if (d % 12 == 0) { role = 1; ri = d / 12; } else if (d % 12 == 6) { role = 2; ri = d / 12; } else if (d % 3 == 1 && F.wid == 0) { role = 3; ri = d / 3; } }
+    const int ksplit = role == 1 ? 0 : (role == 2 ? 1 : (role == 3 ? 2 : 9));
+#pragma unroll 1
+    for (int st = 0; st < 2; ++st) {
+        const int kb = st == 0 ? 0 : ksplit, ke = st == 0 ? ksplit : 9;
+        if (ke > kb) peer_expert_tokens(F, P, layer, m_rows, last, dry, hide, selflag, kb, ke);
+        if (st != 0 || role == 0) continue;
+        const int pmi = ri >> 3, pn = ri & 7, pm = TL / 256 + pmi;
+        if (role == 1) {
+            { pg8::Gemm g{(const bf16_t*)(F.ws + WS_AO), Wout, TT, DM, DM, DM}; pg8::OneUnit S{pm, pn};
+              pg8::EpiResid E{(float*)(F.ws + WS_X), (const float*)(F.ws + WS_MOD) + (size_t)layer * 3 * 12288, 2, layer == 0 ? P.x : (const float*)(F.ws + WS_X), layer == 0 ? P.ctx : (const float*)(F.ws + WS_X) + (size_t)TL * DM};
+              pg8::gemm_phase<pg8::EpiResid, pg8::OneUnit>(ldsl, g, S, E, F.wid); }
+            asm volatile("s_waitcnt vmcnt(0)" ::: "memory"); __syncthreads();
+            if (F.wid == 0 && fresh_lane() == 0) { __builtin_amdgcn_fence(__ATOMIC_RELEASE, "agent"); asm volatile("s_waitcnt vmcnt(0)" ::: "memory"); (void)xb_add(ctl + 64 + 64 * pmi, 1u);
+                           ctl_wait(ctl + 64 + 64 * pmi, 8u); __builtin_amdgcn_fence(__ATOMIC_ACQUIRE, "agent"); }
+            __syncthreads();
+            { const int r0 = pm * 256 + pn * 32 + F.wid * 4; norm_rows(F, P, layer, 1, r0, r0 + 4, 1); }
+            asm volatile("s_waitcnt vmcnt(0)" ::: "memory"); __syncthreads();
+            if (F.wid == 0 && fresh_lane() == 0) { __builtin_amdgcn_fence(__ATOMIC_RELEASE, "agent"); asm volatile("s_waitcnt vmcnt(0)" ::: "memory"); (void)xb_add(ctl + 192 + 64 * pmi, 1u); }
+        } else if (role == 2) {
+            __syncthreads();
+            if (F.wid == 0 && fresh_lane() == 0) { ctl_wait(ctl + 192 + 64 * pmi, 8u); __builtin_amdgcn_fence(__ATOMIC_ACQUIRE, "agent"); }
+            __syncthreads();
+            { pg8::Gemm g{(const bf16_t*)(F.ws + WS_H), (const bf16_t*)(F.ws + WS_WPQ) + (size_t)layer * DM * DM, TT, DM, DM, DM}; pg8::OneUnit S{pm, pn};
+              pg8::EpiBf16 E{(bf16_t*)(F.ws + WS_PQ), DM};
+              pg8::gemm_phase<pg8::EpiBf16, pg8::OneUnit>(ldsl, g, S, E, F.wid); }
+            asm volatile("s_waitcnt vmcnt(0)" ::: "memory"); __syncthreads();
+            if (F.wid == 0 && fresh_lane() == 0) { __builtin_amdgcn_fence(__ATOMIC_RELEASE, "agent"); asm volatile("s_waitcnt vmcnt(0)" ::: "memory"); (void)xb_add(ctl + 320, 1u); }
+        } else {
+            ctl_wait(ctl + 320, 16u); __builtin_amdgcn_fence(__ATOMIC_ACQUIRE, "agent");
+            peer_select_unit(F, layer, (TL / 64) * 8 + ri);
+            __builtin_amdgcn_fence(__ATOMIC_RELEASE, "agent");
+            asm volatile("s_waitcnt vmcnt(0)" ::: "memory");
+            if (fresh_lane() == 0) (void)xb_add(selflag, 1u);
+        }
+    }
+}
+
+__device__ __forceinline__ void qkv_odd_phase(const Ctx& F, CParams& P, int e, int layer, LAS unsigned char* ldsl) {
+    if (!ctx_sel_hidden(F)) { qkv_odd_rows(F, P, e, F.vcu * 8 + F.wid, TT, F.G * 8); return; }
+    const int vx = F.vcu & 31, xq = F.vcu >> 5;
+    if (vx >= 29) {
+        const int i = xq * 3 + vx - 29, pmi = i / 12, pn = i % 12;
+        unsigned* cnt = (unsigned*)(F.ws + WS_CTL) + 8192 + layer * 512 + 384 + 64 * pmi;
+        { pg8::Gemm g{(const bf16_t*)(F.ws + WS_H), (const bf16_t*)(F.ws + WS_WINC) + (size_t)e * C_IN * DM, TT, C_IN, DM, DM}; pg8::OneUnit S{TL / 256 + pmi, pn};
+          pg8::EpiBf16V E{(bf16_t*)(F.ws + WS_P1), C_IN, (bf16_t*)(F.ws + WS_V1), 10, 512};
+          pg8::gemm_phase<pg8::EpiBf16V, pg8::OneUnit>(ldsl, g, S, E, F.wid); }
+        asm volatile("s_waitcnt vmcnt(0)" ::: "memory"); __syncthreads();
+        if (F.wid == 0 && fresh_lane() == 0) { __builtin_amdgcn_fence(__ATOMIC_RELEASE, "agent"); asm volatile("s_waitcnt vmcnt(0)" ::: "memory"); (void)xb_add(cnt, 1u);
+                                               ctl_wait(cnt, 12u); __builtin_amdgcn_fence(__ATOMIC_ACQUIRE, "agent"); }
+        __syncthreads();
+        qkv_odd_rows(F, P, e, TL + pmi * 256 + pn * 8 + F.wid, TL + pmi * 256 + 256, 96);
+    } else qkv_odd_rows(F, P, e, (F.vcu - 3 * xq) * 8 + F.wid, TL, 232 * 8);
 }
 
 constexpr int N_PHASES = 1 + 2 * 11 + 2 * 9 - 3;
@@ -1178,14 +1346,15 @@
         if (layer == 0) PHASE(1, norm_phase(F, P, layer, 0, TT));
         PHASE(2, { const bf16_t* W = even ? (const bf16_t*)(ws + WS_WINAB) + (size_t)e * AB_INP * DM : (const bf16_t*)(ws + WS_WINC) + (size_t)e * C_IN * DM;
                 const int N = even ? AB_INP : C_IN;
-                pg8::Gemm g{Hb, W, TT, N, DM, DM}; pg8::StaticOrder S; S.init(TT, N, F.G, F.bx);
-                pg8::EpiBf16 E{P1, N};
-                pg8::gemm_phase<pg8::EpiBf16, pg8::StaticOrder>(ldsl, g, S, E, F.wid); });
+                const int m2 = (!even && ctx_sel_hidden(F)) ? TL : TT;
+                pg8::Gemm g{Hb, W, m2, N, DM, DM}; pg8::StaticOrder S; S.init(m2, N, F.G, F.bx);
+                pg8::EpiBf16V E{P1, N, even ? (bf16_t*)(ws + WS_V2) : (bf16_t*)(ws + WS_V1), even ? 14 : 10, even ? 1024 : 512};
+                pg8::gemm_phase<pg8::EpiBf16V, pg8::StaticOrder>(ldsl, g, S, E, F.wid); });
         if (even) {
             PHASE(3, { { pg8::Gemm g{P1, (const bf16_t*)(ws + WS_WUQ) + (size_t)e * 1536 * 768, TT, 1536, 768, AB_INP}; pg8::StaticOrder S; S.init(TT, 1536, F.G, F.bx);
                       pg8::EpiBf16 E{(bf16_t*)(ws + WS_QA), 1536};
                       pg8::gemm_phase<pg8::EpiBf16, pg8::StaticOrder>(ldsl, g, S, E, F.wid); }
-                    { pg8::Gemm g{P1 + 768, (const bf16_t*)(ws + WS_WUKV) + (size_t)e * 2048 * 512, TT, 2048, 512, AB_INP}; pg8::StaticOrder S; S.init(TT, 2048, F.G, F.bx);
+                    { pg8::Gemm g{P1 + 768, (const bf16_t*)(ws + WS_WUKV) + (size_t)e * 2048 * 512, TT, 2048, 512, AB_INP}; pg8::StaticOrder S; S.init(TT, 2048, F.G, F.G - 1 - F.bx);
                       pg8::EpiBf16 E{(bf16_t*)(ws + WS_KV), 2048};
                       pg8::gemm_phase<pg8::EpiBf16, pg8::StaticOrder>(ldsl, g, S, E, F.wid); } });
             PHASE(4, qkv_even_phase(F, P, e));
@@ -1195,19 +1364,20 @@
                     if constexpr (ATT_SEL & 2) attn_phase<64, 2, 2048, 16, 16, 8>(F, (const bf16_t*)(ws + WS_Q2), (const bf16_t*)(ws + WS_K2), (const bf16_t*)(ws + WS_V2), (bf16_t*)(ws + WS_OF), 0, !lastl, ((const float*)(ws + WS_LAM))[4 + layer * 2 + 1]); });
             PHASE(6, merge_even_phase(F, P, e, layer, m_post));
         } else {
-            PHASE(7, qkv_odd_phase(F, P, e));
+            PHASE(7, qkv_odd_phase(F, P, e, layer, ldsl));
             PHASE(8, attn_phase<128, GQA_SD, 2048, 16, 4, 4>(F, (const bf16_t*)(ws + WS_Q1), (const bf16_t*)(ws + WS_K1), (const bf16_t*)(ws + WS_V1), (bf16_t*)(ws + WS_AO), 0, !lastl, ((const float*)(ws + WS_LAM))[4 + layer * 2]));
         }
         PHASE(10, { const bf16_t* W = even ? (const bf16_t*)(ws + WS_WOUTAB) + (size_t)e * DM * DM : (const bf16_t*)(ws + WS_WOUTC) + (size_t)e * DM * DM;
-                pg8::Gemm g{(const bf16_t*)(ws + WS_AO), W, m_post, DM, DM, DM}; pg8::StaticOrder S; S.init(m_post, DM, F.G, F.bx);
-                pg8::EpiResid E{X, mod + (size_t)layer * 3 * 12288, 2};
+                const int m10 = ctx_sel_hidden(F) ? TL : m_post; pg8::Gemm g{(const bf16_t*)(ws + WS_AO), W, m10, DM, DM, DM}; pg8::StaticOrder S; S.init(m10, DM, F.G, F.bx);
+                pg8::EpiResid E{X, mod + (size_t)layer * 3 * 12288, 2, layer == 0 ? P.x : (const float*)X, layer == 0 ? P.ctx : (const float*)X + (size_t)TL * DM};
                 pg8::gemm_phase<pg8::EpiResid, pg8::StaticOrder>(ldsl, g, S, E, F.wid); });
-        PHASE(1, norm_phase(F, P, layer, 1, m_post));
-        PHASE(11, { pg8::Gemm g{Hb, (const bf16_t*)(ws + WS_WPQ) + (size_t)layer * DM * DM, m_post, DM, DM, DM}; pg8::StaticOrder S; S.init(m_post, DM, F.G, F.bx);
+        PHASE(1, norm_phase(F, P, layer, 1, ctx_sel_hidden(F) ? TL : m_post));
+        PHASE(11, { const int m11 = ctx_sel_hidden(F) ? TL : m_post; pg8::Gemm g{Hb, (const bf16_t*)(ws + WS_WPQ) + (size_t)layer * DM * DM, m11, DM, DM, DM}; pg8::StaticOrder S; S.init(m11, DM, F.G, F.bx);
                 pg8::EpiBf16 E{(bf16_t*)(ws + WS_PQ), DM};
                 pg8::gemm_phase<pg8::EpiBf16, pg8::StaticOrder>(ldsl, g, S, E, F.wid); });
         PHASE(12, peer_select_phase(F, layer, m_post));
-        PHASE(13, peer_expert_phase(F, P, layer, m_post, lastl, dry));
+        PHASE(13, { const bf16_t* W = even ? (const bf16_t*)(ws + WS_WOUTAB) + (size_t)e * DM * DM : (const bf16_t*)(ws + WS_WOUTC) + (size_t)e * DM * DM;
+                peer_expert_phase(F, P, layer, m_post, lastl, dry, ldsl, W); });
     }
 #undef PHASE
 }
```

Result: faster. 12.25 ms (-6.3%).
